# Kernel optimization log

Hardware: AMD Instinct MI355X
Metric: run time of the kernel (lower is better)

The kernel has to match this reference:

```python
"""Hybrid diffusion / flow-matching backbone layer over latent tokens with a context prefix.

Inputs:
  x      (BATCH, SEQ, D_MODEL)      noisy latent tokens (flattened GRID_W-wide grid)
  c      (BATCH, D_MODEL)           per-sample conditioning vector
  ctx    (BATCH, CTX_LEN, D_MODEL)  context token sequence (un-noised prefix)
  c_ctx  (D_MODEL,)                 learned constant modulation vector for context tokens
  + per-layer weights (leading DEPTH axis) and the final RMSNorm gain.
Output:
  (BATCH, SEQ, D_MODEL) latent stream after DEPTH layers and a final RMSNorm.

Each layer: RMSNorm + adaLN modulation -> ONE combined input projection whose columns are
partitioned between (A) a short gated depthwise-conv mixer and (B) bidirectional multi-scale
retention (chunkwise-recurrent form, 2D rotary on latent q/k); each branch has a SiLU gate
path, its own projection to D_MODEL, the two branches are merged by per-channel sigmoid gates
computed from the input, then one output projection and an adaLN-gated residual add.
"""
import jax, jax.numpy as jnp
from jax import lax
import numpy as np

D_MODEL = 1024
BATCH = 4
SEQ = 4096
DEPTH = 1

CTX_LEN = 256
GRID_W = 64
CONV_WIDTH = D_MODEL
CONV_K = 3
RET_HEADS = 8
RET_DV = D_MODEL // RET_HEADS
RET_DK = RET_DV // 2
RET_QK_WIDTH = RET_HEADS * RET_DK
RET_V_WIDTH = RET_HEADS * RET_DV
CHUNK = 128
ROPE_BASE = 10000.0
EPS = 1e-6
IN_WIDTHS = (CONV_WIDTH, CONV_WIDTH, CONV_WIDTH, CONV_WIDTH,
             RET_QK_WIDTH, RET_QK_WIDTH, RET_V_WIDTH, RET_V_WIDTH, D_MODEL, D_MODEL)
SPLIT_POINTS = tuple(int(s) for s in np.cumsum(IN_WIDTHS)[:-1])
IN_WIDTH = int(sum(IN_WIDTHS))


def rmsnorm(x, w):
    x32 = x.astype(jnp.float32)
    y = x32 * lax.rsqrt(jnp.mean(x32 * x32, axis=-1, keepdims=True) + EPS)
    return (y * w.astype(jnp.float32)).astype(x.dtype)


def dwconv_centred(u, w, b):
    L = u.shape[1]
    pad = CONV_K // 2
    up = jnp.pad(u, ((0, 0), (pad, pad), (0, 0)))
    return sum(up[:, j:j + L] * w[j] for j in range(CONV_K)) + b


def to_heads(t, d):
    B_, L, _ = t.shape
    return t.reshape(B_, L, RET_HEADS, d).transpose(0, 2, 1, 3)


def rope2d(t):
    L = t.shape[2]
    rows = L // GRID_W
    row = jnp.repeat(jnp.arange(rows), GRID_W).astype(jnp.float32)
    col = jnp.tile(jnp.arange(GRID_W), rows).astype(jnp.float32)
    nf = RET_DK // 4
    inv = ROPE_BASE ** (-jnp.arange(nf, dtype=jnp.float32) / nf)
    ang = jnp.concatenate([row[:, None] * inv, col[:, None] * inv], axis=-1)
    cos = jnp.cos(ang).astype(t.dtype)
    sin = jnp.sin(ang).astype(t.dtype)
    half = RET_DK // 2
    t1, t2 = t[..., :half], t[..., half:]
    return jnp.concatenate([t1 * cos - t2 * sin, t1 * sin + t2 * cos], axis=-1)


def retention_scan(q, k, v, log_gamma, s0):
    """Chunkwise-recurrent retention, one direction.
    o_n = sum_{m<=n} gamma^{n-m} (q_n . k_m) v_m + gamma^{n+1} q_n S0.
    q, k: (B, H, L, dk); v: (B, H, L, dv); log_gamma: (H,); s0: (B, H, dk, dv)."""
    B_, H, L, dk = q.shape
    dv = v.shape[-1]
    n = L // CHUNK
    qc = q.astype(jnp.float32).reshape(B_, H, n, CHUNK, dk)
    kc = k.astype(jnp.float32).reshape(B_, H, n, CHUNK, dk)
    vc = v.astype(jnp.float32).reshape(B_, H, n, CHUNK, dv)
    idx = jnp.arange(CHUNK, dtype=jnp.float32)
    diff = idx[:, None] - idx[None, :]
    dmask = jnp.where(diff >= 0, jnp.exp(log_gamma[:, None, None] * jnp.maximum(diff, 0.0)), 0.0)
    scores = jnp.einsum('bhnid,bhnjd->bhnij', qc, kc) * dmask[None, :, None]
    inner = jnp.einsum('bhnij,bhnjv->bhniv', scores, vc)
    k_dec = jnp.exp(log_gamma[:, None] * (CHUNK - 1 - idx))
    kv = jnp.einsum('bhnjd,hj,bhnjv->bhndv', kc, k_dec, vc)
    chunk_decay = jnp.exp(log_gamma * CHUNK)[None, :, None, None]

    def step(s, kv_c):
        return chunk_decay * s + kv_c, s

    _, s_prev = lax.scan(step, s0.astype(jnp.float32), jnp.moveaxis(kv, 2, 0))
    s_prev = jnp.moveaxis(s_prev, 0, 2)
    q_dec = jnp.exp(log_gamma[:, None] * (idx + 1.0))
    cross = jnp.einsum('bhnid,hi,bhndv->bhniv', qc, q_dec, s_prev)
    return (inner + cross).reshape(B_, H, L, dv)


def bidir_retention(q, k, v, lg_f, lg_b, s0_f, s0_b):
    o_f = retention_scan(q, k, v, lg_f, s0_f)
    flip = lambda t: t[:, :, ::-1]
    o_b = retention_scan(flip(q), flip(k), flip(v), lg_b, s0_b)
    return o_f + flip(o_b)


def ctx_final_states(k, v, lg_f, lg_b):
    Lc = k.shape[2]
    m = jnp.arange(Lc, dtype=jnp.float32)
    k32 = k.astype(jnp.float32)
    v32 = v.astype(jnp.float32)
    dec_f = jnp.exp(lg_f[:, None] * (Lc - 1 - m))
    dec_b = jnp.exp(lg_b[:, None] * m)
    s_f = jnp.einsum('bhmd,hm,bhmv->bhdv', k32, dec_f, v32)
    s_b = jnp.einsum('bhmd,hm,bhmv->bhdv', k32, dec_b, v32)
    return s_f, s_b


def retention_groupnorm(ret, gn_w, dtype):
    mu = jnp.mean(ret, axis=-1, keepdims=True)
    var = jnp.mean(jnp.square(ret - mu), axis=-1, keepdims=True)
    rn = (ret - mu) * lax.rsqrt(var + EPS)
    B_, H, L, dv = rn.shape
    rn = rn.transpose(0, 2, 1, 3).reshape(B_, L, H * dv)
    return (rn * gn_w.astype(jnp.float32)).astype(dtype)


def split_heads(proj, rotary):
    h, bg, cg, za, q, k, v, zb, ga, gb = jnp.split(proj, SPLIT_POINTS, axis=-1)
    q = to_heads(q, RET_DK)
    k = to_heads(k, RET_DK) * (RET_DK ** -0.5)
    v = to_heads(v, RET_DV)
    if rotary:
        q, k = rope2d(q), rope2d(k)
    return (h, bg, cg, za, zb, ga, gb), (q, k, v)


def merge_branches(parts, ret, conv_w, conv_b, gn_w, w_a, w_b, w_out):
    h, bg, cg, za, zb, ga, gb = parts
    conv_out = dwconv_centred(cg * h, conv_w, conv_b)
    y_a = (jax.nn.silu(za) * bg * conv_out) @ w_a
    ret_n = retention_groupnorm(ret, gn_w, h.dtype)
    y_b = (jax.nn.silu(zb) * ret_n) @ w_b
    return (jax.nn.sigmoid(ga) * y_a + jax.nn.sigmoid(gb) * y_b) @ w_out


def setup_inputs(seed: int = 0) -> dict:
    key = jax.random.key(seed)
    ks = jax.random.split(key, 20)
    f32 = jnp.float32
    nrm = lambda k, shape, s: jax.random.normal(k, shape, f32) * s
    base_gamma = 1.0 - 2.0 ** (-5.0 - np.arange(RET_HEADS, dtype=np.float32))
    base_logit = jnp.asarray(np.log(base_gamma / (1.0 - base_gamma)), f32)
    decay_logit = base_logit[None, None, :] + nrm(ks[10], (DEPTH, 2, RET_HEADS), 0.1)
    return {
        "x": nrm(ks[0], (BATCH, SEQ, D_MODEL), 1.0),
        "c": nrm(ks[1], (BATCH, D_MODEL), 1.0),
        "ctx": nrm(ks[2], (BATCH, CTX_LEN, D_MODEL), 1.0),
        "c_ctx": nrm(ks[3], (D_MODEL,), 1.0),
        "norm_w": 1.0 + nrm(ks[4], (DEPTH, D_MODEL), 0.02),
        "ada_w": nrm(ks[5], (DEPTH, D_MODEL, 3 * D_MODEL), 0.5 * D_MODEL ** -0.5),
        "ada_b": nrm(ks[6], (DEPTH, 3 * D_MODEL), 0.02),
        "w_in": nrm(ks[7], (DEPTH, D_MODEL, IN_WIDTH), D_MODEL ** -0.5),
        "conv_w": nrm(ks[8], (DEPTH, CONV_K, CONV_WIDTH), CONV_K ** -0.5),
        "conv_b": nrm(ks[9], (DEPTH, CONV_WIDTH), 0.02),
        "decay_logit": decay_logit,
        "gn_w": 1.0 + nrm(ks[11], (DEPTH, RET_V_WIDTH), 0.02),
        "w_a": nrm(ks[12], (DEPTH, CONV_WIDTH, D_MODEL), CONV_WIDTH ** -0.5),
        "w_b": nrm(ks[13], (DEPTH, RET_V_WIDTH, D_MODEL), RET_V_WIDTH ** -0.5),
        "w_out": nrm(ks[14], (DEPTH, D_MODEL, D_MODEL), D_MODEL ** -0.5),
        "final_norm_w": 1.0 + nrm(ks[15], (D_MODEL,), 0.02),
    }


def reference(x, c, ctx, c_ctx, norm_w, ada_w, ada_b, w_in, conv_w, conv_b,
              decay_logit, gn_w, w_a, w_b, w_out, final_norm_w):
    for l in range(DEPTH):
        mod_x = jax.nn.silu(c) @ ada_w[l] + ada_b[l]
        sh_x, sc_x, g_x = jnp.split(mod_x[:, None, :], 3, axis=-1)
        mod_c = jax.nn.silu(c_ctx) @ ada_w[l] + ada_b[l]
        sh_c, sc_c, g_c = jnp.split(mod_c, 3, axis=-1)
        xm = rmsnorm(x, norm_w[l]) * (1.0 + sc_x) + sh_x
        cm = rmsnorm(ctx, norm_w[l]) * (1.0 + sc_c) + sh_c
        parts_x, (qx, kx, vx) = split_heads(xm @ w_in[l], rotary=True)
        parts_c, (qc, kc, vc) = split_heads(cm @ w_in[l], rotary=False)
        lg = jax.nn.log_sigmoid(decay_logit[l].astype(jnp.float32))
        s_f, s_b = ctx_final_states(kc, vc, lg[0], lg[1])
        ret_x = bidir_retention(qx, kx, vx, lg[0], lg[1], s_f, s_b)
        y_x = merge_branches(parts_x, ret_x, conv_w[l], conv_b[l], gn_w[l], w_a[l], w_b[l], w_out[l])
        if l < DEPTH - 1:
            zeros = jnp.zeros_like(s_f)
            ret_c = bidir_retention(qc, kc, vc, lg[0], lg[1], zeros, zeros)
            y_c = merge_branches(parts_c, ret_c, conv_w[l], conv_b[l], gn_w[l], w_a[l], w_b[l], w_out[l])
            ctx = ctx + g_c * y_c
        x = x + g_x * y_x
    return rmsnorm(x, final_norm_w)
```

## Files before the change

### kernel.hip

```cpp
#include <hip/hip_runtime.h>
#include <cstdio>
#include <cstdint>

#ifndef MK_LAUNCH_PER_PHASE
#define MK_LAUNCH_PER_PHASE 0
#endif
#ifndef MK_NAIVE_MASK
#define MK_NAIVE_MASK 0x00u
#endif

#ifndef MK_REP_MASK
#define MK_REP_MASK 0u
#endif
#ifndef MK_PHASES
#define MK_PHASES 0x1ff
#endif
#ifndef MK_NAIVE_AVAIL
#define MK_NAIVE_AVAIL 0xffu
#endif
#define DI __device__ __forceinline__
#define LAS __attribute__((address_space(3)))
typedef unsigned short bf16_t;
typedef float f32x4 __attribute__((ext_vector_type(4)));
typedef float f32x2 __attribute__((ext_vector_type(2)));
typedef unsigned u32x4 __attribute__((ext_vector_type(4)));
typedef unsigned u32x2 __attribute__((ext_vector_type(2)));
typedef short bf16x8 __attribute__((ext_vector_type(8)));
typedef short s16x4 __attribute__((ext_vector_type(4)));
typedef short v4i16_t __attribute__((ext_vector_type(4)));

constexpr int NB = 4, SEQ = 4096, DM = 1024, MTOK = NB * SEQ, CTXL = 256, MCTX = NB * CTXL, MALL = MTOK + MCTX;
constexpr int NIN = 9216, NH = 8, DK = 64, DV = 128, CHK = 128, NCHK = SEQ / CHK;
constexpr float EPS = 1e-6f;
constexpr size_t MiB = 1u << 20;
constexpr size_t WS_MOD = 0;
constexpr size_t WS_ROPE = 65536;
constexpr size_t WS_WA = 2 * MiB, WS_WB = 4 * MiB, WS_WOUT = 6 * MiB, WS_WIN = 8 * MiB;
constexpr size_t WS_XM = 26 * MiB;
constexpr size_t WS_KV = 8 * MiB;
constexpr size_t WS_KVC = 40 * MiB;
constexpr size_t WS_RET = 8 * MiB;
constexpr size_t WS_HC = 60 * MiB;
constexpr size_t WS_ST = 60 * MiB;
constexpr size_t WS_MM = 60 * MiB;
constexpr size_t WS_P = 92 * MiB;
constexpr size_t WS_Q = 124 * MiB, WS_K = 140 * MiB, WS_V = 156 * MiB, WS_SZB = 188 * MiB;
constexpr size_t WS_KC = 220 * MiB, WS_VC = 221 * MiB;
constexpr size_t WS_UB = 223 * MiB;
constexpr size_t WS_END = 255 * MiB;
constexpr int LDS_BYTES = 147456;
constexpr int LDS_MISC = 139264;
constexpr size_t WS_BAR = 131072, WS_BAR_BYTES = 65536;
constexpr size_t WS_PCNT = WS_BAR + 16384, WS_SLOTS = 1 * MiB;
constexpr int LDS_TAB = 132096;

DI float bf2f(bf16_t v) { return __uint_as_float((unsigned)v << 16); }
DI float bflo(unsigned w) { return __uint_as_float(w << 16); }
DI float bfhi(unsigned w) { return __uint_as_float(w & 0xffff0000u); }
typedef __bf16 bf16x2_t __attribute__((ext_vector_type(2)));
DI unsigned cvt_pk_bf16(float lo, float hi) { const f32x2 f = {lo, hi}; const bf16x2_t v = __builtin_convertvector(f, bf16x2_t); return __builtin_bit_cast(unsigned, v); }
DI bf16_t f2bf(float f) { return (bf16_t)(cvt_pk_bf16(f, 0.f) & 0xffffu); }
DI float wave_sum(float v) {
#pragma unroll
    for (int o = 1; o < 64; o <<= 1) v += __shfl_xor(v, o);
    return v;
}
struct Tid { int tid, lane, wave; };
DI Tid opaque_tid() { int t = threadIdx.x; asm volatile("" : "+v"(t)); Tid r; r.tid = t; r.lane = t & 63; r.wave = __builtin_amdgcn_readfirstlane(t >> 6); return r; }
DI float siluf(float x) { return x * __builtin_amdgcn_rcpf(1.f + __expf(-x)); }
DI float log2_gamma(const float* decay_logit, int dir, int h) {
    const float x = decay_logit[dir * NH + h];
    const float ls = fminf(x, 0.f) - log1pf(expf(-fabsf(x)));
    return ls * 1.4426950408889634f;
}

namespace pg8 {
constexpr int BM = 256, BK = 64, HALF = 128, HTB = HALF * BK * 2, STAGE_BYTES = 8 * HTB, NXCD = 8, WGM = 8;
DI int lds_byte(int r, int c) { const int st = (r >> 4) * 2 + (c >> 5), rr = r & 15, cc = c & 31, ob = rr * 64 + cc * 2; return st * 1024 + (ob ^ (((ob >> 9) & 1) << 5)); }
DI void stage_rc(int b, int& R, int& C) { const int st = b / 1024, sb = b % 1024, swz = sb ^ (((sb >> 9) & 1) << 5); R = (st >> 1) * 16 + swz / 64; C = (st & 1) * 32 + (swz % 64) / 2; }
DI int perm32(int rho) { const int n = rho >> 4, i = rho & 15; return 8 * (i >> 2) + 4 * n + (i & 3); }
struct Unit { int pm, pn; };
DI void tile_of(int L, int nM, int nN, Unit& u) {
    const int nwg = nM * nN; int wgid = L;
    { const int q = nwg / NXCD, r = nwg % NXCD, xcd = wgid % NXCD, off = wgid / NXCD; wgid = (xcd < r ? xcd * (q + 1) : r * (q + 1) + (xcd - r) * q) + off; }
    const int nig = WGM * nN, gid = wgid / nig, fm = gid * WGM, gsz = (nM - fm) < WGM ? (nM - fm) : WGM;
    u.pm = fm + ((wgid % nig) % gsz); u.pn = (wgid % nig) / gsz;
}
template <int NSEG, class Epi, class Sched>
DI void gemm_phase(LAS unsigned char* lds, const char* const (&Ab)[2], const char* const (&Bb)[2], const Sched& S, const Epi& E) {
    constexpr int K = 1024, NTS = K / BK;
    constexpr int nt = NSEG * NTS;
    const Tid T = opaque_tid();
    const int tid = T.tid, wid = T.wave, lane = T.lane, wr = wid >> 2, wc = wid & 3, fr = lane & 15, fq = lane >> 4;
    unsigned voffA[2], voffB[2];
#pragma unroll
    for (int i = 0; i < 2; ++i) { int R, C; stage_rc(tid * 16 + i * 8192, R, C); const int Rb = (R & ~31) + perm32(R & 31);
        voffA[i] = (unsigned)(R * K + C) * 2u; voffB[i] = (unsigned)(Rb * K + C) * 2u; }
    constexpr size_t kstep = (size_t)(BK * 2);
    constexpr size_t hstep = (size_t)HALF * K * 2;
    constexpr size_t tstep = 2 * hstep;
    const unsigned ldsw = (unsigned)wid * 1024u;
    const int aoff = lds_byte(wr * 64 + fr, fq * 8), boff = lds_byte(wc * 32 + fr, fq * 8);
#define PG8_SA(b, h) (((b) * 2 + (h)) * HTB)
#define PG8_SB(b, h) ((4 + (b) * 2 + (h)) * HTB)
#define PG8_STAGE(bufoff, gbase, voff) do { _Pragma("unroll") for (int _i = 0; _i < 2; ++_i) \
        __builtin_amdgcn_global_load_lds((const unsigned*)((const char*)(gbase) + (voff)[_i]), (LAS unsigned*)(lds + (bufoff) + ldsw + _i * 8192), 16, 0, 0); } while (0)
#define PG8_LDA(dst, b, h) do { _Pragma("unroll") for (int m = 0; m < 4; ++m) _Pragma("unroll") for (int k = 0; k < 2; ++k) dst[m][k] = *(const LAS bf16x8*)(lds + PG8_SA(b, h) + aoff + m * 2048 + k * 1024); } while (0)
#define PG8_LDB(dst, b, h) do { _Pragma("unroll") for (int n = 0; n < 2; ++n) _Pragma("unroll") for (int k = 0; k < 2; ++k) dst[n][k] = *(const LAS bf16x8*)(lds + PG8_SB(b, h) + boff + n * 2048 + k * 1024); } while (0)
#define PG8_MMA(ai, bj, At, Bt) do { __builtin_amdgcn_s_setprio(1); _Pragma("unroll") for (int m = 0; m < 4; ++m) _Pragma("unroll") for (int n = 0; n < 2; ++n) _Pragma("unroll") for (int k = 0; k < 2; ++k) \
        acc[ai][bj][m][n] = __builtin_amdgcn_mfma_f32_16x16x32_bf16(Bt[n][k], At[m][k], acc[ai][bj][m][n], 0, 0, 0); __builtin_amdgcn_s_setprio(0); } while (0)
#define PG8_WAIT_V(n) asm volatile("s_waitcnt vmcnt(" #n ")" ::: "memory")
#define PG8_WAIT_L(n) asm volatile("s_waitcnt lgkmcnt(" #n ")" ::: "memory")
#define PG8_BAR __builtin_amdgcn_s_barrier()
#define PG8_SCHED __builtin_amdgcn_sched_barrier(0)
#define PG8_TA(u, t) (Ab[(t) / NTS] + (size_t)(u).pm * tstep + (size_t)((t) % NTS) * kstep)
#define PG8_TB(u, t) (Bb[(t) / NTS] + (size_t)(u).pn * tstep + (size_t)((t) % NTS) * kstep)
    Unit cur, nxt; int ui = 0;
    if (!S.next(0, cur)) return;
    f32x4 acc[2][2][4][2];
#pragma unroll
    for (int a = 0; a < 2; ++a)
#pragma unroll
        for (int b = 0; b < 2; ++b)
#pragma unroll
            for (int m = 0; m < 4; ++m)
#pragma unroll
                for (int n = 0; n < 2; ++n) acc[a][b][m][n] = (f32x4){0.f, 0.f, 0.f, 0.f};
    bf16x8 At[4][2], B0[2][2], B1[2][2];
    {
        const char* cA = PG8_TA(cur, 0); const char* cB = PG8_TB(cur, 0);
        PG8_STAGE(PG8_SB(0, 0), cB, voffB); PG8_STAGE(PG8_SB(0, 1), cB + hstep, voffB); PG8_STAGE(PG8_SA(0, 0), cA, voffA); PG8_STAGE(PG8_SA(0, 1), cA + hstep, voffA);
        if (wr == 1) PG8_BAR;
        PG8_WAIT_V(2); PG8_BAR;
        PG8_STAGE(PG8_SB(1, 0), cB + kstep, voffB); PG8_STAGE(PG8_SA(1, 0), cA + kstep, voffA); PG8_STAGE(PG8_SB(1, 1), cB + hstep + kstep, voffB);
        PG8_WAIT_V(6); PG8_BAR;
    }
    for (;;) {
        const bool has_next = S.next(ui + 1, nxt);
        const Unit nu = has_next ? nxt : cur;
        for (int t = 0; t < nt; t += 2) {
            if (NSEG == 2 && t == NTS) E.mid(acc, cur, wr, wc, fr, fq);
            const bool last = (t == nt - 2);
            const char* a1 = PG8_TA(cur, t + 1);
            const char* a2 = last ? PG8_TA(nu, 0) : PG8_TA(cur, t + 2); const char* b2 = last ? PG8_TB(nu, 0) : PG8_TB(cur, t + 2);
            const char* a3 = a2 + kstep; const char* b3 = b2 + kstep;
            PG8_LDB(B0, 0, 0); PG8_LDB(B1, 0, 1); PG8_SCHED; PG8_LDA(At, 0, 0); PG8_STAGE(PG8_SA(1, 1), a1 + hstep, voffA);
            PG8_WAIT_V(8); PG8_WAIT_L(0); PG8_BAR; PG8_MMA(0, 0, At, B0); PG8_MMA(0, 1, At, B1); PG8_BAR; PG8_SCHED;
            PG8_LDA(At, 0, 1); PG8_STAGE(PG8_SB(0, 0), b2, voffB); PG8_STAGE(PG8_SB(0, 1), b2 + hstep, voffB); PG8_STAGE(PG8_SA(0, 0), a2, voffA);
            PG8_WAIT_V(8); PG8_WAIT_L(0); PG8_BAR; PG8_MMA(1, 0, At, B0); PG8_MMA(1, 1, At, B1); PG8_BAR; PG8_SCHED;
            PG8_LDB(B0, 1, 0); PG8_LDB(B1, 1, 1); PG8_SCHED; PG8_LDA(At, 1, 0); PG8_STAGE(PG8_SA(0, 1), a2 + hstep, voffA);
            PG8_WAIT_V(8); PG8_WAIT_L(0); PG8_BAR; PG8_MMA(0, 0, At, B0); PG8_MMA(0, 1, At, B1); PG8_BAR; PG8_SCHED;
            PG8_LDA(At, 1, 1); PG8_STAGE(PG8_SB(1, 0), b3, voffB); PG8_STAGE(PG8_SB(1, 1), b3 + hstep, voffB); PG8_STAGE(PG8_SA(1, 0), a3, voffA);
            PG8_WAIT_V(8); PG8_WAIT_L(0); PG8_BAR; PG8_MMA(1, 0, At, B0); PG8_MMA(1, 1, At, B1); PG8_BAR; PG8_SCHED;
        }
        if (wr == 0) PG8_BAR;
        E(acc, cur, wr, wc, fr, fq);
        if (!has_next) break;
#pragma unroll
        for (int a = 0; a < 2; ++a)
#pragma unroll
            for (int b = 0; b < 2; ++b)
#pragma unroll
                for (int m = 0; m < 4; ++m)
#pragma unroll
                    for (int n = 0; n < 2; ++n) acc[a][b][m][n] = (f32x4){0.f, 0.f, 0.f, 0.f};
        cur = nxt; ++ui;
        if (wr == 1) PG8_BAR;
    }
    PG8_WAIT_V(0);
    PG8_BAR;
#undef PG8_SA
#undef PG8_SB
#undef PG8_STAGE
#undef PG8_LDA
#undef PG8_LDB
#undef PG8_MMA
#undef PG8_WAIT_V
#undef PG8_WAIT_L
#undef PG8_BAR
#undef PG8_SCHED
#undef PG8_TA
#undef PG8_TB
}
}


#define XB_TMO      128
#define XB_XCNT(j)  (256  + 64 * (j))
#define XB_XSUB(j)  (1280 + 64 * (j))
#define XB_XGEN(j)  (2304 + 64 * (j))
#define XB_TOP      3328
#define XB_TOPGEN   3392
#define XCD_BAR_WORDS 3456
#define XB_SPIN_CAP (1u << 18)
DI unsigned xb_ld(unsigned* p)              { return __hip_atomic_load(p, __ATOMIC_RELAXED, __HIP_MEMORY_SCOPE_AGENT); }
DI unsigned xb_add(unsigned* p, unsigned v) { return __hip_atomic_fetch_add(p, v, __ATOMIC_RELAXED, __HIP_MEMORY_SCOPE_AGENT); }
DI unsigned xb_xcc_id() { return (unsigned)__builtin_amdgcn_s_getreg((3 << 11) | 20) & 0xFu; }
#define XB_SPIN(cond, bar) do { unsigned _sp = 0; while (cond) { __builtin_amdgcn_s_sleep(1); \
    if ((++_sp & 255u) == 0u) { if (xb_ld(&(bar)[XB_TMO])) break; if (_sp > XB_SPIN_CAP) { atomicAdd(&(bar)[XB_TMO], 1u); break; } } } } while (0)
struct XcdBarrier { unsigned* bar; unsigned x; volatile LAS unsigned* st; };
DI XcdBarrier xcd_barrier_post(unsigned* bar, volatile LAS unsigned* st) {
    XcdBarrier b; b.bar = bar; b.x = xb_xcc_id(); b.st = st;
    if (threadIdx.x == 0) (void)xb_add(&bar[XB_XCNT(b.x)], 1u);
    return b;
}
DI void xcd_barrier_complete(unsigned* bar, unsigned x, unsigned& nloc, unsigned& nx) {
    const unsigned G = gridDim.x * gridDim.y * gridDim.z;
    unsigned sum, cnt, mine, sp = 0u;
    for (;;) {
        sum = 0u; cnt = 0u; mine = 0u;
#pragma unroll
        for (unsigned j = 0; j < 16; ++j) { const unsigned c = xb_ld(&bar[XB_XCNT(j)]); sum += c; cnt += (c > 0u) ? 1u : 0u; mine = (j == x) ? c : mine; }
        if (sum == G) break;
        __builtin_amdgcn_s_sleep(1);
        if ((++sp & 255u) == 0u) { if (xb_ld(&bar[XB_TMO])) break; if (sp > XB_SPIN_CAP) { atomicAdd(&bar[XB_TMO], 1u); break; } }
    }
    nloc = mine > 0u ? mine : 1u; nx = cnt > 0u ? cnt : 1u;
}
DI void xcd_barrier(const XcdBarrier& b) {
    asm volatile("s_waitcnt vmcnt(0)" ::: "memory");
    __syncthreads();
    if (threadIdx.x == 0) {
        unsigned* bar = b.bar;
        __builtin_amdgcn_s_waitcnt(0);
        unsigned nloc = b.st[0], nx = b.st[1];
        if (nloc == 0u) { xcd_barrier_complete(bar, b.x, nloc, nx); b.st[0] = nloc; b.st[1] = nx; }
        const unsigned old = xb_add(&bar[XB_XSUB(b.x)], 1u);
        const unsigned gen = old / nloc;
        if (old + 1u == (gen + 1u) * nloc) {
            __builtin_amdgcn_fence(__ATOMIC_RELEASE, "agent");
            asm volatile("s_waitcnt vmcnt(0)" ::: "memory");
            const unsigned og = xb_add(&bar[XB_TOP], 1u);
            const unsigned tg = og / nx;
            if (og + 1u == (tg + 1u) * nx) xb_add(&bar[XB_TOPGEN], 1u);
            else XB_SPIN(xb_ld(&bar[XB_TOPGEN]) == tg, bar);
            __builtin_amdgcn_fence(__ATOMIC_ACQUIRE, "agent");
            xb_add(&bar[XB_XGEN(b.x)], 1u);
            asm volatile("s_waitcnt vmcnt(0)" ::: "memory");
        } else {
            XB_SPIN(xb_ld(&bar[XB_XGEN(b.x)]) == gen, bar);
            __builtin_amdgcn_fence(__ATOMIC_ACQUIRE, "agent");
            asm volatile("s_waitcnt vmcnt(0)" ::: "memory");
        }
    }
    __syncthreads();
}

struct Args { const float* in[16]; float* out; unsigned char* ws; int ph_lo, ph_hi; unsigned naive; int pad; };
struct Ctx {
    LAS unsigned char* lds;
    const float *x, *c, *ctx, *c_ctx, *norm_w, *ada_w, *ada_b, *w_in, *conv_w, *conv_b, *decay_logit, *gn_w, *w_a, *w_b, *w_out, *final_w;
    float* out; unsigned char* ws;
    float* MOD; f32x2* ROPE;
    bf16_t *WA, *WB, *WOUT, *WIN, *XM, *KV, *KVC, *HC, *ST, *MM, *P, *Q, *K, *V, *SZB, *KC, *VC, *UB, *R, *SGB;
    float* RET;
};

DI int win_dest(int o) {
    if (o < 4096) { const int g = o >> 10, ch = o & 1023; return 256 * (ch >> 6) + 64 * g + (ch & 63); }
    if (o < 5120) { const int qk = (o - 4096) >> 9, oo = (o - 4096) & 511, head = oo >> 6, i = oo & 63, t = head >> 2, hh = head & 3;
        return 256 * (16 + 2 * qk + t) + (i < 32 ? 32 * hh + i : 128 + 32 * hh + (i - 32)); }
    if (o < 7168) return o;
    { const int gs = (o - 7168) >> 10, ch = (o - 7168) & 1023; return 256 * (28 + (ch >> 7)) + 128 * gs + (ch & 127); }
}
DI void p0_transpose_item(const float* W, int K, int N, bf16_t* WT, bool permute, LAS float* scr, int item, int lane) {
    const int nblk = N / 32, kb = item / nblk, nb = item % nblk, k0 = 64 * kb, n0 = 32 * nb;
#pragma unroll 8
    for (int i = 0; i < 32; ++i) { const int kk = 2 * i + (lane >> 5); scr[kk * 33 + (lane & 31)] = W[(size_t)(k0 + kk) * N + n0 + (lane & 31)]; }
    asm volatile("s_waitcnt lgkmcnt(0)" ::: "memory");
    const int c = lane & 7; const int d0 = permute ? win_dest(n0) : n0;
#pragma unroll
    for (int j = 0; j < 4; ++j) { const int n = (lane >> 3) + 8 * j; const LAS float* s = scr + (8 * c) * 33 + n;
        u32x4 o; o.x = cvt_pk_bf16(s[0 * 33], s[1 * 33]); o.y = cvt_pk_bf16(s[2 * 33], s[3 * 33]); o.z = cvt_pk_bf16(s[4 * 33], s[5 * 33]); o.w = cvt_pk_bf16(s[6 * 33], s[7 * 33]);
        *(u32x4*)(WT + (size_t)(d0 + n) * K + k0 + 8 * c) = o; }
    asm volatile("s_waitcnt lgkmcnt(0)" ::: "memory");
}
DI void p0_prologue(const Ctx& F) {
    const Tid T = opaque_tid();
    if (blockIdx.x < 48) {
        LAS float* red = (LAS float*)F.lds;
        const int n0 = 64 * blockIdx.x, k0 = 128 * T.wave;
        float a[5] = {0.f, 0.f, 0.f, 0.f, 0.f};
#pragma unroll 8
        for (int k = 0; k < 128; ++k) {
            const float w = F.ada_w[(size_t)(k0 + k) * 3072 + n0 + T.lane];
#pragma unroll
            for (int v = 0; v < 5; ++v) { const float cv = v < 4 ? F.c[v * 1024 + k0 + k] : F.c_ctx[k0 + k]; a[v] += siluf(cv) * w; }
        }
#pragma unroll
        for (int v = 0; v < 5; ++v) red[(T.wave * 5 + v) * 64 + T.lane] = a[v];
        __syncthreads();
        if (T.tid < 320) { const int v = T.tid >> 6, l = T.tid & 63; float s = F.ada_b[n0 + l];
#pragma unroll
            for (int w = 0; w < 8; ++w) s += red[(w * 5 + v) * 64 + l];
            F.MOD[v * 3072 + n0 + l] = s; }
        __syncthreads();
    }
    if (blockIdx.x == 48) {
        for (int e = T.tid; e < 1024; e += 512) { const int p = e >> 4, f = e & 15; const float inv = powf(10000.f, -(float)f / 16.f); const float ang = (float)p * inv;
            F.ROPE[e] = (f32x2){cosf(ang), sinf(ang)}; }
    }
    LAS float* scr = (LAS float*)(F.lds + T.wave * 16384);
    const int gw = blockIdx.x * 8 + T.wave, NGW = gridDim.x * 8;
    constexpr int I_IN = 16 * (NIN / 32), I_SQ = 16 * 32;
    for (int it = gw; it < I_IN + 3 * I_SQ; it += NGW) {
        int r = it;
        if (r < I_IN) { p0_transpose_item(F.w_in, 1024, NIN, F.WIN, true, scr, r, T.lane); continue; } r -= I_IN;
        if (r < I_SQ) { p0_transpose_item(F.w_a, 1024, 1024, F.WA, false, scr, r, T.lane); continue; } r -= I_SQ;
        if (r < I_SQ) { p0_transpose_item(F.w_b, 1024, 1024, F.WB, false, scr, r, T.lane); continue; } r -= I_SQ;
        p0_transpose_item(F.w_out, 1024, 1024, F.WOUT, false, scr, r, T.lane);
    }
}
DI void p1_rows(const Ctx& F) {
    const Tid T = opaque_tid();
    const int gw = blockIdx.x * 8 + T.wave, NGW = gridDim.x * 8;
    for (int m = gw; m < MALL; m += NGW) {
        const float* xr; int mb;
        if (m < MTOK) { xr = F.x + (size_t)m * DM; mb = m >> 12; } else { xr = F.ctx + (size_t)(m - MTOK) * DM; mb = 4; }
        f32x4 v[4]; float ss = 0.f;
#pragma unroll
        for (int j = 0; j < 4; ++j) { v[j] = ((const f32x4*)xr)[T.lane + 64 * j]; ss += (v[j].x * v[j].x + v[j].y * v[j].y) + (v[j].z * v[j].z + v[j].w * v[j].w); }
        const float rstd = 1.0f / sqrtf(wave_sum(ss) * (1.f / DM) + EPS);
        const float* mod = F.MOD + mb * 3072;
#pragma unroll
        for (int j = 0; j < 4; ++j) { const int col = 4 * (T.lane + 64 * j);
            const f32x4 w = *(const f32x4*)(F.norm_w + col), sh = *(const f32x4*)(mod + col), sc = *(const f32x4*)(mod + 1024 + col);
            const f32x4 y = (v[j] * rstd * w) * (sc + 1.0f) + sh;
            u32x2 o; o.x = cvt_pk_bf16(y.x, y.y); o.y = cvt_pk_bf16(y.z, y.w);
            *(u32x2*)(F.XM + (size_t)m * DM + col) = o; }
    }
}
struct Sched1 {
    int G, c;
    DI bool next(int i, pg8::Unit& u) const {
        const int L = i * G + c;
        if (L < 64 * 36) { pg8::tile_of(L, 64, 36, u); return true; }
        const int e = L - 64 * 36; if (e >= 24) return false;
        u.pm = 64 + e / 6; u.pn = 18 + e % 6; return true;
    }
};
struct Epi1 {
    unsigned char* ws; bf16_t *R, *SGB; const f32x2* rope;
    DI void mid(f32x4 (&)[2][2][4][2], const pg8::Unit&, int, int, int, int) const {}
    DI void operator()(const f32x4 (&acc)[2][2][4][2], const pg8::Unit& u, int wr, int wc, int fr, int fq) const {
        const int pn = u.pn, row0 = u.pm * 256 + wr * 64 + fr, x0 = wc * 32 + 8 * fq;
        const bool isctx = u.pm >= 64;
        if (pn < 16) {
            bf16_t* dst = (bf16_t*)(ws + (wc < 2 ? WS_HC : WS_P)) + 64 * pn + (x0 & 63);
#pragma unroll
            for (int ai = 0; ai < 2; ++ai)
#pragma unroll
                for (int m = 0; m < 4; ++m) { const size_t row = row0 + ai * 128 + m * 16;
                    f32x4 o[2];
#pragma unroll
                    for (int n = 0; n < 2; ++n) { const f32x4 a = acc[ai][0][m][n], b = acc[ai][1][m][n];
                        if (wc < 2) o[n] = a * b;
                        else { o[n].x = a.x * siluf(b.x); o[n].y = a.y * siluf(b.y); o[n].z = a.z * siluf(b.z); o[n].w = a.w * siluf(b.w); } }
                    u32x4 w; w.x = cvt_pk_bf16(o[0].x, o[0].y); w.y = cvt_pk_bf16(o[0].z, o[0].w); w.z = cvt_pk_bf16(o[1].x, o[1].y); w.w = cvt_pk_bf16(o[1].z, o[1].w);
                    *(u32x4*)(dst + row * 1024) = w; }
        } else if (pn < 20) {
            const int t = (pn - 16) & 1, isk = (pn - 16) >> 1, head = 4 * t + wc, i0 = 8 * fq;
            const float scale = isk ? 0.125f : 1.0f;
            bf16_t* base = (bf16_t*)(ws + (isk ? (isctx ? WS_KC : WS_K) : WS_Q));
#pragma unroll
            for (int ai = 0; ai < 2; ++ai)
#pragma unroll
                for (int m = 0; m < 4; ++m) { const int row = row0 + ai * 128 + m * 16; const int orow = isctx ? row - MTOK : row;
                    const int pos = row & 4095, pidx = (fq < 2) ? (pos >> 6) : (pos & 63);
                    const f32x2* rp = rope + pidx * 16 + (fq & 1) * 8;
                    float o1[8], o2[8];
#pragma unroll
                    for (int e = 0; e < 8; ++e) { f32x2 cs = rp[e]; if (isctx) cs = (f32x2){1.f, 0.f};
                        const float t1 = acc[ai][0][m][e >> 2][e & 3], t2 = acc[ai][1][m][e >> 2][e & 3];
                        o1[e] = (t1 * cs.x - t2 * cs.y) * scale; o2[e] = (t1 * cs.y + t2 * cs.x) * scale; }
                    u32x4 w1, w2; w1.x = cvt_pk_bf16(o1[0], o1[1]); w1.y = cvt_pk_bf16(o1[2], o1[3]); w1.z = cvt_pk_bf16(o1[4], o1[5]); w1.w = cvt_pk_bf16(o1[6], o1[7]);
                    w2.x = cvt_pk_bf16(o2[0], o2[1]); w2.y = cvt_pk_bf16(o2[2], o2[3]); w2.z = cvt_pk_bf16(o2[4], o2[5]); w2.w = cvt_pk_bf16(o2[6], o2[7]);
                    bf16_t* d = base + (size_t)orow * 512 + head * 64 + i0;
                    *(u32x4*)d = w1; *(u32x4*)(d + 32) = w2; }
        } else if (pn < 28) {
            const bool isz = pn >= 24;
            bf16_t* base = (bf16_t*)(ws + (isz ? WS_SZB : (isctx ? WS_VC : WS_V)));
            const int colt = 256 * (pn - (isz ? 24 : 20)) + x0;
#pragma unroll
            for (int ai = 0; ai < 2; ++ai)
#pragma unroll
                for (int m = 0; m < 4; ++m) { const int row = row0 + ai * 128 + m * 16; const int orow = isctx ? row - MTOK : row;
#pragma unroll
                    for (int bj = 0; bj < 2; ++bj) { f32x4 a = acc[ai][bj][m][0], b = acc[ai][bj][m][1];
                        if (isz) { a.x = siluf(a.x); a.y = siluf(a.y); a.z = siluf(a.z); a.w = siluf(a.w); b.x = siluf(b.x); b.y = siluf(b.y); b.z = siluf(b.z); b.w = siluf(b.w); }
                        u32x4 w; w.x = cvt_pk_bf16(a.x, a.y); w.y = cvt_pk_bf16(a.z, a.w); w.z = cvt_pk_bf16(b.x, b.y); w.w = cvt_pk_bf16(b.z, b.w);
                        *(u32x4*)(base + (size_t)orow * 1024 + colt + bj * 128) = w; } }
        } else {
            const int col = 128 * (pn - 28) + x0;
#pragma unroll
            for (int ai = 0; ai < 2; ++ai)
#pragma unroll
                for (int m = 0; m < 4; ++m) { const size_t row = row0 + ai * 128 + m * 16;
                    float rr[8], sg[8];
#pragma unroll
                    for (int e = 0; e < 8; ++e) { const float ga = acc[ai][0][m][e >> 2][e & 3], gb = acc[ai][1][m][e >> 2][e & 3];
                        const float ea = __expf(-ga), eb = __expf(-gb); sg[e] = 1.f / (1.f + eb); rr[e] = (1.f + eb) / (1.f + ea); }
                    u32x4 w1, w2; w1.x = cvt_pk_bf16(rr[0], rr[1]); w1.y = cvt_pk_bf16(rr[2], rr[3]); w1.z = cvt_pk_bf16(rr[4], rr[5]); w1.w = cvt_pk_bf16(rr[6], rr[7]);
                    w2.x = cvt_pk_bf16(sg[0], sg[1]); w2.y = cvt_pk_bf16(sg[2], sg[3]); w2.z = cvt_pk_bf16(sg[4], sg[5]); w2.w = cvt_pk_bf16(sg[6], sg[7]);
                    *(u32x4*)(R + row * 1024 + col) = w1; *(u32x4*)(SGB + row * 1024 + col) = w2; }
        }
    }
};
DI void n2_inproj(const Ctx& F) {
    const Tid T = opaque_tid();
    const size_t NT = (size_t)gridDim.x * 512, gt = (size_t)blockIdx.x * 512 + T.tid;
    for (size_t idx = gt; idx < (size_t)(MALL / 4) * 1024; idx += NT) {
        const int ch = (int)(idx & 1023), t0 = (int)(idx >> 10) * 4;
        const bool doqk = ch < 512 && (ch & 63) < 32;
        float a[12][4];
#pragma unroll
        for (int o = 0; o < 12; ++o)
#pragma unroll
            for (int j = 0; j < 4; ++j) a[o][j] = 0.f;
        for (int k = 0; k < 1024; ++k) {
            const float* wr = F.w_in + (size_t)k * NIN;
            float xv[4];
#pragma unroll
            for (int j = 0; j < 4; ++j) xv[j] = bf2f(F.XM[(size_t)(t0 + j) * 1024 + k]);
            float w[12];
            w[0] = wr[ch]; w[1] = wr[1024 + ch]; w[2] = wr[2048 + ch]; w[3] = wr[3072 + ch]; w[4] = wr[5120 + ch]; w[5] = wr[6144 + ch]; w[6] = wr[7168 + ch]; w[7] = wr[8192 + ch];
            if (doqk) { w[8] = wr[4096 + ch]; w[9] = wr[4096 + ch + 32]; w[10] = wr[4608 + ch]; w[11] = wr[4608 + ch + 32]; } else { w[8] = w[9] = w[10] = w[11] = 0.f; }
#pragma unroll
            for (int o = 0; o < 12; ++o)
#pragma unroll
                for (int j = 0; j < 4; ++j) a[o][j] += xv[j] * w[o];
        }
#pragma unroll
        for (int j = 0; j < 4; ++j) { const int t = t0 + j;
            if (t < MTOK) {
                const size_t o = (size_t)t * 1024 + ch;
                F.HC[o] = f2bf(a[2][j] * a[0][j]); F.P[o] = f2bf(siluf(a[3][j]) * a[1][j]); F.V[o] = f2bf(a[4][j]); F.SZB[o] = f2bf(siluf(a[5][j]));
                const float sga = 1.f / (1.f + __expf(-a[6][j])), sgb = 1.f / (1.f + __expf(-a[7][j]));
                F.R[o] = f2bf(sga / sgb); F.SGB[o] = f2bf(sgb);
                if (doqk) { const int i = ch & 63, pos = t & 4095; const int pidx = i < 16 ? (pos >> 6) : (pos & 63); const f32x2 cs = F.ROPE[pidx * 16 + (i & 15)];
                    const size_t q = (size_t)t * 512 + ch;
                    F.Q[q] = f2bf(a[8][j] * cs.x - a[9][j] * cs.y); F.Q[q + 32] = f2bf(a[8][j] * cs.y + a[9][j] * cs.x);
                    F.K[q] = f2bf((a[10][j] * cs.x - a[11][j] * cs.y) * 0.125f); F.K[q + 32] = f2bf((a[10][j] * cs.y + a[11][j] * cs.x) * 0.125f); }
            } else {
                const int tc = t - MTOK;
                F.VC[(size_t)tc * 1024 + ch] = f2bf(a[4][j]);
                if (doqk) { F.KC[(size_t)tc * 512 + ch] = f2bf(a[10][j] * 0.125f); F.KC[(size_t)tc * 512 + ch + 32] = f2bf(a[11][j] * 0.125f); }
            }
        }
    }
}
DI bf16x8 tr2(const LAS unsigned char* p, int delta) {
    const s16x4 lo = __builtin_bit_cast(s16x4, __builtin_amdgcn_ds_read_tr16_b64_v4i16((LAS v4i16_t*)p));
    const s16x4 hi = __builtin_bit_cast(s16x4, __builtin_amdgcn_ds_read_tr16_b64_v4i16((LAS v4i16_t*)(p + delta)));
    return __builtin_shufflevector(lo, hi, 0, 1, 2, 3, 4, 5, 6, 7);
}
DI u32x4 scale8(u32x4 w, float s) {
    u32x4 o; o.x = cvt_pk_bf16(bflo(w.x) * s, bfhi(w.x) * s); o.y = cvt_pk_bf16(bflo(w.y) * s, bfhi(w.y) * s); o.z = cvt_pk_bf16(bflo(w.z) * s, bfhi(w.z) * s); o.w = cvt_pk_bf16(bflo(w.w) * s, bfhi(w.w) * s); return o;
}
DI void p3_kv(const Ctx& F) {
    const Tid T = opaque_tid();
    LAS unsigned char* KFI = F.lds; LAS unsigned char* KBI = F.lds + 20480; LAS unsigned char* VI = F.lds + 40960;
    const int tid = T.tid, lane = T.lane, w = T.wave, g = lane >> 4, q = (lane & 15) >> 2, p = lane & 3;
    for (int it = blockIdx.x; it < 1024 + 64; it += gridDim.x) {
        int bh; const bf16_t *kp, *vp; bf16_t *of, *ob;
        if (it < 1024) { bh = it >> 5; const int c = it & 31; const size_t tok0 = (size_t)(bh >> 3) * SEQ + c * CHK;
            kp = (const bf16_t*)(F.ws + WS_K) + tok0 * 512 + (bh & 7) * 64; vp = (const bf16_t*)(F.ws + WS_V) + tok0 * 1024 + (bh & 7) * 128;
            of = (bf16_t*)(F.ws + WS_KV) + ((size_t)(0 * 32 + bh) * 32 + c) * 8192; ob = (bf16_t*)(F.ws + WS_KV) + ((size_t)(1 * 32 + bh) * 32 + c) * 8192; }
        else { const int e = it - 1024; bh = e >> 1; const int cc = e & 1; const size_t tok0 = (size_t)(bh >> 3) * CTXL + cc * CHK;
            kp = (const bf16_t*)(F.ws + WS_KC) + tok0 * 512 + (bh & 7) * 64; vp = (const bf16_t*)(F.ws + WS_VC) + tok0 * 1024 + (bh & 7) * 128;
            of = (bf16_t*)(F.ws + WS_KVC) + ((size_t)(0 * 32 + bh) * 2 + cc) * 8192; ob = (bf16_t*)(F.ws + WS_KVC) + ((size_t)(1 * 32 + bh) * 2 + cc) * 8192; }
        const float l2f = log2_gamma(F.decay_logit, 0, bh & 7), l2b = log2_gamma(F.decay_logit, 1, bh & 7);
        { const int row = tid >> 2, seg = tid & 3;
            const u32x4 k0 = *(const u32x4*)(kp + (size_t)row * 512 + seg * 16), k1 = *(const u32x4*)(kp + (size_t)row * 512 + seg * 16 + 8);
            const float df = exp2f(l2f * (float)(127 - row)), db = exp2f(l2b * (float)row);
            *(LAS u32x4*)(KFI + row * 160 + seg * 32) = scale8(k0, df); *(LAS u32x4*)(KFI + row * 160 + seg * 32 + 16) = scale8(k1, df);
            *(LAS u32x4*)(KBI + row * 160 + seg * 32) = scale8(k0, db); *(LAS u32x4*)(KBI + row * 160 + seg * 32 + 16) = scale8(k1, db);
#pragma unroll
            for (int i = 0; i < 4; ++i) *(LAS u32x4*)(VI + row * 288 + seg * 64 + 16 * i) = *(const u32x4*)(vp + (size_t)row * 1024 + seg * 32 + 8 * i);
        }
        __syncthreads();
        f32x4 acc[2][4];
#pragma unroll
        for (int d = 0; d < 2; ++d)
#pragma unroll
            for (int nb = 0; nb < 4; ++nb) acc[d][nb] = (f32x4){0.f, 0.f, 0.f, 0.f};
#pragma unroll
        for (int s = 0; s < 4; ++s) {
            const bf16x8 a = tr2(VI + (32 * s + 8 * g + q) * 288 + (16 * w + 4 * p) * 2, 4 * 288);
#pragma unroll
            for (int nb = 0; nb < 4; ++nb) {
                const bf16x8 bfw = tr2(KFI + (32 * s + 8 * g + q) * 160 + (16 * nb + 4 * p) * 2, 4 * 160);
                const bf16x8 bbw = tr2(KBI + (32 * s + 8 * g + q) * 160 + (16 * nb + 4 * p) * 2, 4 * 160);
                acc[0][nb] = __builtin_amdgcn_mfma_f32_16x16x32_bf16(a, bfw, acc[0][nb], 0, 0, 0);
                acc[1][nb] = __builtin_amdgcn_mfma_f32_16x16x32_bf16(a, bbw, acc[1][nb], 0, 0, 0);
            }
        }
#pragma unroll
        for (int nb = 0; nb < 4; ++nb)
#pragma unroll
            for (int r = 0; r < 4; ++r) { const int o = (16 * w + 4 * g + r) * 64 + 16 * nb + (lane & 15);
                of[o] = f2bf(acc[0][nb][r]); ob[o] = f2bf(acc[1][nb][r]); }
        __syncthreads();
    }
}
DI void p3_ua(const Ctx& F) {
    const Tid T = opaque_tid();
    const size_t NT = (size_t)gridDim.x * 512, gt = (size_t)blockIdx.x * 512 + T.tid;
    for (size_t idx = gt; idx < (size_t)MTOK * 128; idx += NT) {
        const int t = (int)(idx >> 7), c8 = (int)(idx & 127) * 8, pos = t & 4095;
        const bf16_t* hp = F.HC + (size_t)t * 1024 + c8;
        const u32x4 z = (u32x4){0u, 0u, 0u, 0u};
        const u32x4 h0 = pos > 0 ? *(const u32x4*)(hp - 1024) : z, h1 = *(const u32x4*)hp, h2 = pos < SEQ - 1 ? *(const u32x4*)(hp + 1024) : z;
        const u32x4 pv = *(const u32x4*)(F.P + (size_t)t * 1024 + c8);
        float o[8];
#pragma unroll
        for (int e = 0; e < 8; ++e) { const unsigned a = h0[e >> 1], b = h1[e >> 1], c = h2[e >> 1], pp = pv[e >> 1];
            const float x0 = (e & 1) ? bfhi(a) : bflo(a), x1 = (e & 1) ? bfhi(b) : bflo(b), x2 = (e & 1) ? bfhi(c) : bflo(c), pf = (e & 1) ? bfhi(pp) : bflo(pp);
            const float cv = F.conv_w[c8 + e] * x0 + F.conv_w[1024 + c8 + e] * x1 + F.conv_w[2048 + c8 + e] * x2 + F.conv_b[c8 + e];
            o[e] = pf * cv; }
        u32x4 w; w.x = cvt_pk_bf16(o[0], o[1]); w.y = cvt_pk_bf16(o[2], o[3]); w.z = cvt_pk_bf16(o[4], o[5]); w.w = cvt_pk_bf16(o[6], o[7]);
        *(u32x4*)(F.P + (size_t)t * 1024 + c8) = w;
    }
}
DI void p4_scan(const Ctx& F) {
    const Tid T = opaque_tid();
    const size_t NT = (size_t)gridDim.x * 512, gt = (size_t)blockIdx.x * 512 + T.tid;
    for (size_t idx = gt; idx < (size_t)2 * 32 * 4096; idx += NT) {
        const int e2 = (int)(idx & 4095), bh = (int)(idx >> 12) & 31, dir = (int)(idx >> 17);
        const float g = exp2f(log2_gamma(F.decay_logit, dir, bh & 7) * 128.f);
        const unsigned* kvc = (const unsigned*)(F.KVC + ((size_t)(dir * 32 + bh) * 2) * 8192) + e2;
        const unsigned* kv = (const unsigned*)(F.KV + ((size_t)(dir * 32 + bh) * 32) * 8192) + e2;
        unsigned* st = (unsigned*)(F.ST + ((size_t)(dir * 32 + bh) * 32) * 8192) + e2;
        const unsigned c0 = kvc[0], c1 = kvc[4096];
        float s0, s1;
        if (dir == 0) { s0 = g * bflo(c0) + bflo(c1); s1 = g * bfhi(c0) + bfhi(c1); } else { s0 = bflo(c0) + g * bflo(c1); s1 = bfhi(c0) + g * bfhi(c1); }
#pragma unroll 8
        for (int i = 0; i < 32; ++i) { const int c = dir == 0 ? i : 31 - i;
            const unsigned v = kv[(size_t)c * 4096];
            st[(size_t)c * 4096] = cvt_pk_bf16(s0, s1);
            s0 = g * s0 + bflo(v); s1 = g * s1 + bfhi(v); }
    }
}
DI void n4_recurrence(const Ctx& F) {
    const Tid T = opaque_tid();
    const int gw = blockIdx.x * 8 + T.wave, NGW = gridDim.x * 8, d = T.lane;
    for (int task = gw; task < 32 * 128; task += NGW) {
        const int bh = task >> 7, v = task & 127, b = bh >> 3, h = bh & 7;
        const float gf = exp2f(log2_gamma(F.decay_logit, 0, h)), gb = exp2f(log2_gamma(F.decay_logit, 1, h));
        float s = 0.f;
        for (int m = 0; m < CTXL; ++m) { const size_t t = (size_t)b * CTXL + m; s = gf * s + bf2f(F.KC[t * 512 + h * 64 + d]) * bf2f(F.VC[t * 1024 + h * 128 + v]); }
        const float sF = s; s = 0.f;
        for (int m = CTXL - 1; m >= 0; --m) { const size_t t = (size_t)b * CTXL + m; s = gb * s + bf2f(F.KC[t * 512 + h * 64 + d]) * bf2f(F.VC[t * 1024 + h * 128 + v]); }
        const float sB = s;
        s = sF;
        for (int n = 0; n < SEQ; ++n) { const size_t t = (size_t)b * SEQ + n; s = gf * s + bf2f(F.K[t * 512 + h * 64 + d]) * bf2f(F.V[t * 1024 + h * 128 + v]);
            const float o = wave_sum(bf2f(F.Q[t * 512 + h * 64 + d]) * s); if (d == 0) F.RET[t * 1024 + h * 128 + v] = o; }
        s = sB;
        for (int n = SEQ - 1; n >= 0; --n) { const size_t t = (size_t)b * SEQ + n; s = gb * s + bf2f(F.K[t * 512 + h * 64 + d]) * bf2f(F.V[t * 1024 + h * 128 + v]);
            const float o = wave_sum(bf2f(F.Q[t * 512 + h * 64 + d]) * s); if (d == 0) F.RET[t * 1024 + h * 128 + v] += o; }
    }
}
DI void n5_groupnorm(const Ctx& F) {
    const Tid T = opaque_tid();
    const int gw = blockIdx.x * 8 + T.wave, NGW = gridDim.x * 8;
    for (int task = gw; task < MTOK * NH; task += NGW) {
        const int t = task >> 3, h = task & 7; const size_t o = (size_t)t * 1024 + h * 128 + 2 * T.lane;
        const float a = F.RET[o], b = F.RET[o + 1];
        const float mu = wave_sum(a + b) * (1.f / 128.f); const float da = a - mu, db = b - mu;
        const float var = wave_sum(da * da + db * db) * (1.f / 128.f); const float rstd = 1.0f / sqrtf(var + EPS);
        const float ra = da * rstd * F.gn_w[h * 128 + 2 * T.lane], rb = db * rstd * F.gn_w[h * 128 + 2 * T.lane + 1];
        *(unsigned*)(F.UB + o) = cvt_pk_bf16(bf2f(F.SZB[o]) * ra, bf2f(F.SZB[o + 1]) * rb);
    }
}
DI void p5_ret(const Ctx& F) {
    const Tid T = opaque_tid();
    LAS unsigned char* KI = F.lds; LAS unsigned char* VI = F.lds + 20480; LAS unsigned char* SF = F.lds + 57344; LAS unsigned char* SB = F.lds + 75776;
    const int tid = T.tid, lane = T.lane, w = T.wave, g = lane >> 4, q = (lane & 15) >> 2, p = lane & 3, l15 = lane & 15;
    for (int it = blockIdx.x; it < 1024; it += gridDim.x) {
        const int bh = it >> 5, c = it & 31, h = bh & 7; const size_t tok0 = (size_t)(bh >> 3) * SEQ + c * CHK;
        const bf16_t* kp = F.K + tok0 * 512 + h * 64; const bf16_t* vp = F.V + tok0 * 1024 + h * 128; const bf16_t* qp = F.Q + tok0 * 512 + h * 64;
        const bf16_t* stf = F.ST + ((size_t)(0 * 32 + bh) * 32 + c) * 8192; const bf16_t* stb = F.ST + ((size_t)(1 * 32 + bh) * 32 + c) * 8192;
        const float l2f = log2_gamma(F.decay_logit, 0, h), l2b = log2_gamma(F.decay_logit, 1, h);
        { const int row = tid >> 2, seg = tid & 3;
#pragma unroll
            for (int i = 0; i < 2; ++i) *(LAS u32x4*)(KI + row * 160 + seg * 32 + 16 * i) = *(const u32x4*)(kp + (size_t)row * 512 + seg * 16 + 8 * i);
#pragma unroll
            for (int i = 0; i < 4; ++i) *(LAS u32x4*)(VI + row * 288 + seg * 64 + 16 * i) = *(const u32x4*)(vp + (size_t)row * 1024 + seg * 32 + 8 * i);
#pragma unroll
            for (int i = 0; i < 2; ++i) { *(LAS u32x4*)(SF + row * 144 + seg * 32 + 16 * i) = *(const u32x4*)(stf + row * 64 + seg * 16 + 8 * i);
                *(LAS u32x4*)(SB + row * 144 + seg * 32 + 16 * i) = *(const u32x4*)(stb + row * 64 + seg * 16 + 8 * i); }
        }
        const int il = 16 * w + l15;
        bf16x8 qf[2];
#pragma unroll
        for (int ks = 0; ks < 2; ++ks) qf[ks] = *(const bf16x8*)(qp + (size_t)il * 512 + 32 * ks + 8 * g);
        __syncthreads();
        f32x4 accS[8];
#pragma unroll
        for (int jb = 0; jb < 8; ++jb) { accS[jb] = (f32x4){0.f, 0.f, 0.f, 0.f};
#pragma unroll
            for (int ks = 0; ks < 2; ++ks) { const bf16x8 kf = *(const LAS bf16x8*)(KI + (16 * jb + l15) * 160 + (32 * ks + 8 * g) * 2);
                accS[jb] = __builtin_amdgcn_mfma_f32_16x16x32_bf16(kf, qf[ks], accS[jb], 0, 0, 0); } }
        bf16x8 pf[4];
#pragma unroll
        for (int s = 0; s < 4; ++s) { float pv[8];
#pragma unroll
            for (int e = 0; e < 8; ++e) { const int jb = 2 * s + (e >> 2), r = e & 3, j = 16 * jb + 4 * g + r, df = il - j;
                float mk = 0.f; if (df >= 0) mk += exp2f(l2f * (float)df); if (df <= 0) mk += exp2f(l2b * (float)(-df));
                pv[e] = accS[jb][r] * mk; }
            u32x4 pw; pw.x = cvt_pk_bf16(pv[0], pv[1]); pw.y = cvt_pk_bf16(pv[2], pv[3]); pw.z = cvt_pk_bf16(pv[4], pv[5]); pw.w = cvt_pk_bf16(pv[6], pv[7]);
            pf[s] = __builtin_bit_cast(bf16x8, pw); }
        const float decf = exp2f(l2f * (float)(il + 1)), decb = exp2f(l2b * (float)(128 - il));
        f32x4 accO[8];
#pragma unroll
        for (int vb = 0; vb < 8; ++vb) { f32x4 o = (f32x4){0.f, 0.f, 0.f, 0.f};
#pragma unroll
            for (int s = 0; s < 4; ++s) { const bf16x8 vf = tr2(VI + (32 * s + 4 * g + q) * 288 + (16 * vb + 4 * p) * 2, 16 * 288);
                o = __builtin_amdgcn_mfma_f32_16x16x32_bf16(vf, pf[s], o, 0, 0, 0); }
            f32x4 tf = (f32x4){0.f, 0.f, 0.f, 0.f}, tb = (f32x4){0.f, 0.f, 0.f, 0.f};
#pragma unroll
            for (int ks = 0; ks < 2; ++ks) { const bf16x8 sf = *(const LAS bf16x8*)(SF + (16 * vb + l15) * 144 + (32 * ks + 8 * g) * 2);
                const bf16x8 sb = *(const LAS bf16x8*)(SB + (16 * vb + l15) * 144 + (32 * ks + 8 * g) * 2);
                tf = __builtin_amdgcn_mfma_f32_16x16x32_bf16(sf, qf[ks], tf, 0, 0, 0); tb = __builtin_amdgcn_mfma_f32_16x16x32_bf16(sb, qf[ks], tb, 0, 0, 0); }
            accO[vb] = o + tf * decf + tb * decb; __builtin_amdgcn_sched_barrier(0); }
        float sm = 0.f;
#pragma unroll
        for (int vb = 0; vb < 8; ++vb) sm += (accO[vb].x + accO[vb].y) + (accO[vb].z + accO[vb].w);
        sm += __shfl_xor(sm, 16); sm += __shfl_xor(sm, 32);
        const float mu = sm * (1.f / 128.f); float sq = 0.f;
#pragma unroll
        for (int vb = 0; vb < 8; ++vb) { accO[vb] = accO[vb] - mu; sq += (accO[vb].x * accO[vb].x + accO[vb].y * accO[vb].y) + (accO[vb].z * accO[vb].z + accO[vb].w * accO[vb].w); }
        sq += __shfl_xor(sq, 16); sq += __shfl_xor(sq, 32);
        const float rstd = 1.0f / sqrtf(sq * (1.f / 128.f) + EPS);
        __syncthreads();
#pragma unroll
        for (int vb = 0; vb < 8; ++vb) { const f32x4 gw = *(const f32x4*)(F.gn_w + h * 128 + 16 * vb + 4 * g); const f32x4 o = accO[vb] * rstd * gw;
            u32x2 ow; ow.x = cvt_pk_bf16(o.x, o.y); ow.y = cvt_pk_bf16(o.z, o.w);
            *(LAS u32x2*)(VI + il * 288 + (16 * vb + 4 * g) * 2) = ow; }
        __syncthreads();
        { const int row = tid >> 2, seg = tid & 3; const size_t go = (tok0 + row) * 1024 + h * 128 + seg * 32;
#pragma unroll
            for (int i = 0; i < 4; ++i) { const u32x4 o = *(const LAS u32x4*)(VI + row * 288 + seg * 64 + 16 * i); const u32x4 z = *(const u32x4*)(F.SZB + go + 8 * i);
                u32x4 r; r.x = cvt_pk_bf16(bflo(o.x) * bflo(z.x), bfhi(o.x) * bfhi(z.x)); r.y = cvt_pk_bf16(bflo(o.y) * bflo(z.y), bfhi(o.y) * bfhi(z.y));
                r.z = cvt_pk_bf16(bflo(o.z) * bflo(z.z), bfhi(o.z) * bfhi(z.z)); r.w = cvt_pk_bf16(bflo(o.w) * bflo(z.w), bfhi(o.w) * bfhi(z.w));
                *(u32x4*)(F.UB + go + 8 * i) = r; } }
        __syncthreads();
    }
}
struct SchedSq { int G, c; DI bool next(int i, pg8::Unit& u) const { const int L = i * G + c; if (L >= 256) return false; pg8::tile_of(L, 64, 4, u); return true; } };
struct EpiAB {
    const bf16_t* R; const bf16_t* SGB; bf16_t* MM;
    DI void mid(f32x4 (&acc)[2][2][4][2], const pg8::Unit& u, int wr, int wc, int fr, int fq) const { apply<false>(acc, u, wr, wc, fr, fq); }
    DI void operator()(const f32x4 (&acc)[2][2][4][2], const pg8::Unit& u, int wr, int wc, int fr, int fq) const { apply<true>(const_cast<f32x4 (&)[2][2][4][2]>(acc), u, wr, wc, fr, fq); }
    template <bool FIN> DI void apply(f32x4 (&acc)[2][2][4][2], const pg8::Unit& u, int wr, int wc, int fr, int fq) const {
        const bf16_t* src = FIN ? SGB : R;
        const size_t base = (size_t)(u.pm * 256 + wr * 64 + fr) * 1024 + u.pn * 256 + wc * 32 + 8 * fq;
#pragma unroll
        for (int am = 0; am < 4; ++am) { const int ai = am >> 1;
            u32x4 gv[4][2];
#pragma unroll
            for (int m = 2 * (am & 1); m < 2 * (am & 1) + 2; ++m)
#pragma unroll
                for (int bj = 0; bj < 2; ++bj) gv[m][bj] = *(const u32x4*)(src + base + (size_t)(ai * 128 + m * 16) * 1024 + bj * 128);
#pragma unroll
            for (int m = 2 * (am & 1); m < 2 * (am & 1) + 2; ++m)
#pragma unroll
                for (int bj = 0; bj < 2; ++bj) { const u32x4 gq = gv[m][bj];
                    f32x4 a = acc[ai][bj][m][0], b = acc[ai][bj][m][1];
                    a.x *= bflo(gq.x); a.y *= bfhi(gq.x); a.z *= bflo(gq.y); a.w *= bfhi(gq.y); b.x *= bflo(gq.z); b.y *= bfhi(gq.z); b.z *= bflo(gq.w); b.w *= bfhi(gq.w);
                    if (FIN) { u32x4 w; w.x = cvt_pk_bf16(a.x, a.y); w.y = cvt_pk_bf16(a.z, a.w); w.z = cvt_pk_bf16(b.x, b.y); w.w = cvt_pk_bf16(b.z, b.w);
                        *(u32x4*)(MM + base + (size_t)(ai * 128 + m * 16) * 1024 + bj * 128) = w; }
                    else { acc[ai][bj][m][0] = a; acc[ai][bj][m][1] = b; } }
            asm volatile("" ::: "memory");
        }
    }
};
struct EpiOut {
    const float* x; const float* MOD; float* out;
    DI void mid(f32x4 (&)[2][2][4][2], const pg8::Unit&, int, int, int, int) const {}
    DI void operator()(const f32x4 (&acc)[2][2][4][2], const pg8::Unit& u, int wr, int wc, int fr, int fq) const {
        const int col0 = u.pn * 256 + wc * 32 + 8 * fq; const float* gp = MOD + (u.pm >> 4) * 3072 + 2048 + col0;
        f32x4 gx[2][2];
#pragma unroll
        for (int bj = 0; bj < 2; ++bj)
#pragma unroll
            for (int n = 0; n < 2; ++n) gx[bj][n] = *(const f32x4*)(gp + bj * 128 + 4 * n);
#pragma unroll
        for (int ai = 0; ai < 2; ++ai)
#pragma unroll
            for (int m = 0; m < 4; ++m) { const size_t off = (size_t)(u.pm * 256 + ai * 128 + wr * 64 + m * 16 + fr) * 1024 + col0;
#pragma unroll
                for (int bj = 0; bj < 2; ++bj)
#pragma unroll
                    for (int n = 0; n < 2; ++n) { const f32x4 xv = *(const f32x4*)(x + off + bj * 128 + 4 * n); *(f32x4*)(out + off + bj * 128 + 4 * n) = xv + gx[bj][n] * acc[ai][bj][m][n]; }
                if (m & 1) asm volatile("" ::: "memory"); }
    }
};
struct EpiOutNorm {
    const float* x; const float* MOD; float* out; const float* fw; float* slots; unsigned* cnt; LAS float* tab;
    DI void mid(f32x4 (&)[2][2][4][2], const pg8::Unit&, int, int, int, int) const {}
    DI void operator()(const f32x4 (&acc_)[2][2][4][2], const pg8::Unit& u, int wr, int wc, int fr, int fq) const {
        f32x4 (&acc)[2][2][4][2] = const_cast<f32x4 (&)[2][2][4][2]>(acc_);
        const int col0 = u.pn * 256 + wc * 32 + 8 * fq; const float* gp = MOD + (u.pm >> 4) * 3072 + 2048 + col0;
        f32x4 gx[2][2];
#pragma unroll
        for (int bj = 0; bj < 2; ++bj)
#pragma unroll
            for (int n = 0; n < 2; ++n) gx[bj][n] = *(const f32x4*)(gp + bj * 128 + 4 * n);
#pragma unroll
        for (int ai = 0; ai < 2; ++ai)
#pragma unroll
            for (int m = 0; m < 4; ++m) { const int row = u.pm * 256 + ai * 128 + wr * 64 + m * 16 + fr; const size_t off = (size_t)row * 1024 + col0; float ss = 0.f;
#pragma unroll
                for (int bj = 0; bj < 2; ++bj)
#pragma unroll
                    for (int n = 0; n < 2; ++n) { const f32x4 xv = *(const f32x4*)(x + off + bj * 128 + 4 * n); const f32x4 v = xv + gx[bj][n] * acc[ai][bj][m][n]; acc[ai][bj][m][n] = v;
                        ss += (v.x * v.x + v.y * v.y) + (v.z * v.z + v.w * v.w); }
                ss += __shfl_xor(ss, 16); ss += __shfl_xor(ss, 32);
                if (fq == 0) __hip_atomic_store(slots + (size_t)row * 16 + u.pn * 4 + wc, ss, __ATOMIC_RELAXED, __HIP_MEMORY_SCOPE_AGENT);
                if (m & 1) asm volatile("" ::: "memory"); }
        asm volatile("s_waitcnt vmcnt(0)" ::: "memory");
        __syncthreads();
        if (threadIdx.x == 0) {
            unsigned* c = cnt + 64 * u.pm;
            __hip_atomic_fetch_add(c, 1u, __ATOMIC_RELAXED, __HIP_MEMORY_SCOPE_AGENT);
            unsigned sp = 0;
            while (__hip_atomic_load(c, __ATOMIC_RELAXED, __HIP_MEMORY_SCOPE_AGENT) < 4u) { __builtin_amdgcn_s_sleep(1); if (++sp > (1u << 22)) break; }
            __builtin_amdgcn_fence(__ATOMIC_ACQUIRE, "agent");
            asm volatile("s_waitcnt vmcnt(0)" ::: "memory");
        }
        __syncthreads();
        { const int t = threadIdx.x, row = t >> 1, half = t & 1; const float* sp = slots + (size_t)(u.pm * 256 + row) * 16 + half * 8; float s = 0.f;
#pragma unroll
            for (int j = 0; j < 8; ++j) s += __hip_atomic_load(sp + j, __ATOMIC_RELAXED, __HIP_MEMORY_SCOPE_AGENT);
            s += __shfl_xor(s, 1);
            if (half == 0) tab[row] = 1.0f / sqrtf(s * (1.f / 1024.f) + EPS); }
        __syncthreads();
        f32x4 fv[2][2];
#pragma unroll
        for (int bj = 0; bj < 2; ++bj)
#pragma unroll
            for (int n = 0; n < 2; ++n) fv[bj][n] = *(const f32x4*)(fw + col0 + bj * 128 + 4 * n);
#pragma unroll
        for (int ai = 0; ai < 2; ++ai)
#pragma unroll
            for (int m = 0; m < 4; ++m) { const int rl = ai * 128 + wr * 64 + m * 16 + fr; const float r = tab[rl]; const size_t off = (size_t)(u.pm * 256 + rl) * 1024 + col0;
#pragma unroll
                for (int bj = 0; bj < 2; ++bj)
#pragma unroll
                    for (int n = 0; n < 2; ++n) *(f32x4*)(out + off + bj * 128 + 4 * n) = acc[ai][bj][m][n] * r * fv[bj][n]; }
    }
};
DI void n6_ab(const Ctx& F) {
    const Tid T = opaque_tid();
    const size_t NT = (size_t)gridDim.x * 512, gt = (size_t)blockIdx.x * 512 + T.tid;
    for (size_t idx = gt; idx < (size_t)(MTOK / 4) * 1024; idx += NT) {
        const int n = (int)(idx & 1023), t0 = (int)(idx >> 10) * 4; float ya[4] = {0.f, 0.f, 0.f, 0.f}, yb[4] = {0.f, 0.f, 0.f, 0.f};
        for (int k = 0; k < 1024; ++k) { const float wa = F.w_a[(size_t)k * 1024 + n], wb = F.w_b[(size_t)k * 1024 + n];
#pragma unroll
            for (int j = 0; j < 4; ++j) { ya[j] += bf2f(F.P[(size_t)(t0 + j) * 1024 + k]) * wa; yb[j] += bf2f(F.UB[(size_t)(t0 + j) * 1024 + k]) * wb; } }
#pragma unroll
        for (int j = 0; j < 4; ++j) { const size_t o = (size_t)(t0 + j) * 1024 + n; const float sgb = bf2f(F.SGB[o]), sga = bf2f(F.R[o]) * sgb; F.MM[o] = f2bf(sga * ya[j] + sgb * yb[j]); }
    }
}
DI void n7_out(const Ctx& F) {
    const Tid T = opaque_tid();
    const size_t NT = (size_t)gridDim.x * 512, gt = (size_t)blockIdx.x * 512 + T.tid;
    for (size_t idx = gt; idx < (size_t)(MTOK / 4) * 1024; idx += NT) {
        const int n = (int)(idx & 1023), t0 = (int)(idx >> 10) * 4; float y[4] = {0.f, 0.f, 0.f, 0.f};
        for (int k = 0; k < 1024; ++k) { const float w = F.w_out[(size_t)k * 1024 + n];
#pragma unroll
            for (int j = 0; j < 4; ++j) y[j] += bf2f(F.MM[(size_t)(t0 + j) * 1024 + k]) * w; }
#pragma unroll
        for (int j = 0; j < 4; ++j) { const size_t o = (size_t)(t0 + j) * 1024 + n; F.out[o] = F.x[o] + F.MOD[((t0 + j) >> 12) * 3072 + 2048 + n] * y[j]; }
    }
}
DI void p8_final(const Ctx& F) {
    const Tid T = opaque_tid();
    const int gw = blockIdx.x * 8 + T.wave, NGW = gridDim.x * 8;
    for (int m = gw; m < MTOK; m += NGW) {
        f32x4* xr = (f32x4*)(F.out + (size_t)m * DM);
        f32x4 v[4]; float ss = 0.f;
#pragma unroll
        for (int j = 0; j < 4; ++j) { v[j] = xr[T.lane + 64 * j]; ss += (v[j].x * v[j].x + v[j].y * v[j].y) + (v[j].z * v[j].z + v[j].w * v[j].w); }
        const float rstd = 1.0f / sqrtf(wave_sum(ss) * (1.f / DM) + EPS);
#pragma unroll
        for (int j = 0; j < 4; ++j) { const f32x4 w = *(const f32x4*)(F.final_w + 4 * (T.lane + 64 * j)); xr[T.lane + 64 * j] = v[j] * rstd * w; }
    }
}

constexpr int NPH = 9;
__global__ void __launch_bounds__(512, 2) fwd_kernel(Args args) {
    extern __shared__ __attribute__((aligned(16))) unsigned char lds_raw[];
    Ctx F;
    F.lds = (LAS unsigned char*)lds_raw;
    if (threadIdx.x < 16) ((LAS unsigned*)(F.lds + LDS_MISC))[threadIdx.x] = 0u;
    __syncthreads();
    const XcdBarrier bar = xcd_barrier_post((unsigned*)(args.ws + WS_BAR), (volatile LAS unsigned*)(F.lds + LDS_MISC));
    F.x = args.in[0]; F.c = args.in[1]; F.ctx = args.in[2]; F.c_ctx = args.in[3]; F.norm_w = args.in[4]; F.ada_w = args.in[5]; F.ada_b = args.in[6]; F.w_in = args.in[7];
    F.conv_w = args.in[8]; F.conv_b = args.in[9]; F.decay_logit = args.in[10]; F.gn_w = args.in[11]; F.w_a = args.in[12]; F.w_b = args.in[13]; F.w_out = args.in[14]; F.final_w = args.in[15];
    F.out = args.out; unsigned char* ws = args.ws; F.ws = ws;
    F.MOD = (float*)(ws + WS_MOD); F.ROPE = (f32x2*)(ws + WS_ROPE);
    F.WA = (bf16_t*)(ws + WS_WA); F.WB = (bf16_t*)(ws + WS_WB); F.WOUT = (bf16_t*)(ws + WS_WOUT); F.WIN = (bf16_t*)(ws + WS_WIN); F.XM = (bf16_t*)(ws + WS_XM);
    F.KV = (bf16_t*)(ws + WS_KV); F.KVC = (bf16_t*)(ws + WS_KVC); F.HC = (bf16_t*)(ws + WS_HC); F.ST = (bf16_t*)(ws + WS_ST); F.MM = (bf16_t*)(ws + WS_MM);
    F.P = (bf16_t*)(ws + WS_P); F.Q = (bf16_t*)(ws + WS_Q); F.K = (bf16_t*)(ws + WS_K); F.V = (bf16_t*)(ws + WS_V); F.SZB = (bf16_t*)(ws + WS_SZB);
    F.KC = (bf16_t*)(ws + WS_KC); F.VC = (bf16_t*)(ws + WS_VC); F.UB = (bf16_t*)(ws + WS_UB);
    F.R = (bf16_t*)args.out; F.SGB = (bf16_t*)args.out + (size_t)MTOK * DM;
    F.RET = (float*)(ws + WS_RET);
    const int lo = args.ph_lo, hi = args.ph_hi; const unsigned naive = args.naive;
#define IN(k) (lo <= (k) && (k) < hi && ((MK_PHASES >> (k)) & 1))
#define NAIVE(k) (((naive & MK_NAIVE_AVAIL) >> (k)) & 1u)
#define SEAM(k) do { if (IN(k) && IN((k) + 1)) xcd_barrier(bar); } while (0)
#define REP(k) for (int rep_ = 0; rep_ < 1 + (int)((MK_REP_MASK >> (k)) & 1u); ++rep_)
    if (IN(0)) REP(0) { p0_prologue(F); } SEAM(0);
    if (IN(1)) REP(1) { p1_rows(F); } SEAM(1);
    if (IN(2)) REP(2) {
        if (NAIVE(2)) n2_inproj(F);
        else { const char* const Ab[2] = {(const char*)F.XM, (const char*)F.XM}; const char* const Bb[2] = {(const char*)F.WIN, (const char*)F.WIN};
            Sched1 S{(int)gridDim.x, (int)blockIdx.x}; Epi1 E{F.ws, F.R, F.SGB, F.ROPE};
            pg8::gemm_phase<1, Epi1, Sched1>(F.lds, Ab, Bb, S, E); }
    } SEAM(2);
    if (IN(3)) { REP(3) { if (!NAIVE(3)) p3_kv(F); } p3_ua(F); } SEAM(3);
    if (IN(4)) REP(4) { if (NAIVE(4)) n4_recurrence(F); else p4_scan(F); } SEAM(4);
    if (IN(5)) REP(5) { if (NAIVE(5)) n5_groupnorm(F); else p5_ret(F); } SEAM(5);
    if (IN(6)) REP(6) {
        if (NAIVE(6)) n6_ab(F);
        else { const char* const Ab[2] = {(const char*)F.P, (const char*)F.UB}; const char* const Bb[2] = {(const char*)F.WA, (const char*)F.WB};
            SchedSq S{(int)gridDim.x, (int)blockIdx.x}; EpiAB E{F.R, F.SGB, F.MM};
            pg8::gemm_phase<2, EpiAB, SchedSq>(F.lds, Ab, Bb, S, E); }
    } SEAM(6);
    if (IN(7)) REP(7) {
        if (NAIVE(7)) n7_out(F);
        else { const char* const Ab[2] = {(const char*)F.MM, (const char*)F.MM}; const char* const Bb[2] = {(const char*)F.WOUT, (const char*)F.WOUT};
            SchedSq S{(int)gridDim.x, (int)blockIdx.x};
            EpiOutNorm E{F.x, F.MOD, F.out, F.final_w, (float*)(F.ws + WS_SLOTS), (unsigned*)(F.ws + WS_PCNT), (LAS float*)(F.lds + LDS_TAB)};
            pg8::gemm_phase<1, EpiOutNorm, SchedSq>(F.lds, Ab, Bb, S, E); }
    }
    if (NAIVE(7)) { SEAM(7); if (IN(8)) { p8_final(F); } }
#undef IN
#undef NAIVE
#undef SEAM
}

extern "C" void kernel_launch(void* const* d_in, const int* in_sizes, int n_in, void* d_out, int out_size, void* d_ws, size_t ws_size, hipStream_t stream) {
    static int grid = 0;
    if (grid == 0) {
        if (n_in != 16 || out_size != MTOK * DM || ws_size < WS_END) { fprintf(stderr, "kernel_launch: unexpected shapes (n_in %d out %d ws %zu)\n", n_in, out_size, ws_size); grid = -1; return; }
        int dev = 0, cus = 0, per_cu = 0;
        hipGetDevice(&dev); hipDeviceGetAttribute(&cus, hipDeviceAttributeMultiprocessorCount, dev);
        hipFuncSetAttribute((const void*)fwd_kernel, hipFuncAttributeMaxDynamicSharedMemorySize, LDS_BYTES);
        hipOccupancyMaxActiveBlocksPerMultiprocessor(&per_cu, (const void*)fwd_kernel, 512, LDS_BYTES);
        if (per_cu < 1) { fprintf(stderr, "kernel_launch: occupancy query says %d blocks/CU\n", per_cu); per_cu = 1; }
        grid = cus;
        (void)hipGetLastError();
    }
    if (grid < 0) return;
    Args a{};
    for (int i = 0; i < 16; ++i) a.in[i] = (const float*)d_in[i];
    a.out = (float*)d_out; a.ws = (unsigned char*)d_ws; a.naive = MK_NAIVE_MASK;
    hipMemsetAsync((unsigned char*)d_ws + WS_BAR, 0, WS_BAR_BYTES, stream);
#if MK_LAUNCH_PER_PHASE
    for (int ph = 0; ph < NPH; ++ph) { a.ph_lo = ph; a.ph_hi = ph + 1; hipLaunchKernelGGL(fwd_kernel, dim3(grid), dim3(512), LDS_BYTES, stream, a); }
#else
    a.ph_lo = 0; a.ph_hi = NPH;
    hipLaunchKernelGGL(fwd_kernel, dim3(grid), dim3(512), LDS_BYTES, stream, a);
#endif
}
```

Measured before the change: 644.7 us.

## Overlap context GEMM with KV, decouple context state, prefetch chunks in retention

```diff
diff --git a/kernel.hip b/kernel.hip
--- a/kernel.hip
+++ b/kernel.hip
@@ -37,7 +37,7 @@
 constexpr size_t WS_ROPE = 65536;
 constexpr size_t WS_WA = 2 * MiB, WS_WB = 4 * MiB, WS_WOUT = 6 * MiB, WS_WIN = 8 * MiB;
 constexpr size_t WS_XM = 26 * MiB;
-constexpr size_t WS_KV = 8 * MiB;
+constexpr size_t WS_KV = 223 * MiB;
 constexpr size_t WS_KVC = 40 * MiB;
 constexpr size_t WS_RET = 8 * MiB;
 constexpr size_t WS_HC = 60 * MiB;
@@ -91,7 +91,7 @@
     constexpr int K = 1024, NTS = K / BK;
     constexpr int nt = NSEG * NTS;
     const Tid T = opaque_tid();
-    const int tid = T.tid, wid = T.wave, lane = T.lane, wr = wid >> 2, wc = wid & 3, fr = lane & 15, fq = lane >> 4;
+    const int tid = T.tid, wid = T.wave, lane = T.lane, wr = wid >> 2, wc = (wid & 3) ^ (wr << 1), fr = lane & 15, fq = lane >> 4;
     unsigned voffA[2], voffB[2];
 #pragma unroll
     for (int i = 0; i < 2; ++i) { int R, C; stage_rc(tid * 16 + i * 8192, R, C); const int Rb = (R & ~31) + perm32(R & 31);
@@ -253,7 +253,7 @@
     float* out; unsigned char* ws;
     float* MOD; f32x2* ROPE;
     bf16_t *WA, *WB, *WOUT, *WIN, *XM, *KV, *KVC, *HC, *ST, *MM, *P, *Q, *K, *V, *SZB, *KC, *VC, *UB, *R, *SGB;
-    float* RET;
+    float* RET; float* S0;
 };
 
 DI int win_dest(int o) {
@@ -332,12 +332,11 @@
 }
 struct Sched1 {
     int G, c;
-    DI bool next(int i, pg8::Unit& u) const {
-        const int L = i * G + c;
-        if (L < 64 * 36) { pg8::tile_of(L, 64, 36, u); return true; }
-        const int e = L - 64 * 36; if (e >= 24) return false;
-        u.pm = 64 + e / 6; u.pn = 18 + e % 6; return true;
-    }
+    DI bool next(int i, pg8::Unit& u) const { const int L = i * G + c; if (L >= 64 * 36) return false; pg8::tile_of(L, 64, 36, u); return true; }
+};
+struct SchedCtx {
+    int c;
+    DI bool next(int i, pg8::Unit& u) const { if (i > 0 || c >= 24) return false; u.pm = 64 + c / 6; u.pn = 18 + c % 6; return true; }
 };
 struct Epi1 {
     unsigned char* ws; bf16_t *R, *SGB; const f32x2* rope;
@@ -387,7 +386,6 @@
                 for (int m = 0; m < 4; ++m) { const int row = row0 + ai * 128 + m * 16; const int orow = isctx ? row - MTOK : row;
 #pragma unroll
                     for (int bj = 0; bj < 2; ++bj) { f32x4 a = acc[ai][bj][m][0], b = acc[ai][bj][m][1];
-                        if (isz) { a.x = siluf(a.x); a.y = siluf(a.y); a.z = siluf(a.z); a.w = siluf(a.w); b.x = siluf(b.x); b.y = siluf(b.y); b.z = siluf(b.z); b.w = siluf(b.w); }
                         u32x4 w; w.x = cvt_pk_bf16(a.x, a.y); w.y = cvt_pk_bf16(a.z, a.w); w.z = cvt_pk_bf16(b.x, b.y); w.w = cvt_pk_bf16(b.z, b.w);
                         *(u32x4*)(base + (size_t)orow * 1024 + colt + bj * 128) = w; } }
         } else {
@@ -434,7 +432,7 @@
         for (int j = 0; j < 4; ++j) { const int t = t0 + j;
             if (t < MTOK) {
                 const size_t o = (size_t)t * 1024 + ch;
-                F.HC[o] = f2bf(a[2][j] * a[0][j]); F.P[o] = f2bf(siluf(a[3][j]) * a[1][j]); F.V[o] = f2bf(a[4][j]); F.SZB[o] = f2bf(siluf(a[5][j]));
+                F.HC[o] = f2bf(a[2][j] * a[0][j]); F.P[o] = f2bf(siluf(a[3][j]) * a[1][j]); F.V[o] = f2bf(a[4][j]); F.SZB[o] = f2bf(a[5][j]);
                 const float sga = 1.f / (1.f + __expf(-a[6][j])), sgb = 1.f / (1.f + __expf(-a[7][j]));
                 F.R[o] = f2bf(sga / sgb); F.SGB[o] = f2bf(sgb);
                 if (doqk) { const int i = ch & 63, pos = t & 4095; const int pidx = i < 16 ? (pos >> 6) : (pos & 63); const f32x2 cs = F.ROPE[pidx * 16 + (i & 15)];
@@ -457,55 +455,93 @@
 DI u32x4 scale8(u32x4 w, float s) {
     u32x4 o; o.x = cvt_pk_bf16(bflo(w.x) * s, bfhi(w.x) * s); o.y = cvt_pk_bf16(bflo(w.y) * s, bfhi(w.y) * s); o.z = cvt_pk_bf16(bflo(w.z) * s, bfhi(w.z) * s); o.w = cvt_pk_bf16(bflo(w.w) * s, bfhi(w.w) * s); return o;
 }
-DI void p3_kv(const Ctx& F) {
+DI void p3_kv(const Ctx& F, int it0, int it1, int stride) {
     const Tid T = opaque_tid();
     LAS unsigned char* KFI = F.lds; LAS unsigned char* KBI = F.lds + 20480; LAS unsigned char* VI = F.lds + 40960;
     const int tid = T.tid, lane = T.lane, w = T.wave, g = lane >> 4, q = (lane & 15) >> 2, p = lane & 3;
-    for (int it = blockIdx.x; it < 1024 + 64; it += gridDim.x) {
-        int bh; const bf16_t *kp, *vp; bf16_t *of, *ob;
-        if (it < 1024) { bh = it >> 5; const int c = it & 31; const size_t tok0 = (size_t)(bh >> 3) * SEQ + c * CHK;
-            kp = (const bf16_t*)(F.ws + WS_K) + tok0 * 512 + (bh & 7) * 64; vp = (const bf16_t*)(F.ws + WS_V) + tok0 * 1024 + (bh & 7) * 128;
-            of = (bf16_t*)(F.ws + WS_KV) + ((size_t)(0 * 32 + bh) * 32 + c) * 8192; ob = (bf16_t*)(F.ws + WS_KV) + ((size_t)(1 * 32 + bh) * 32 + c) * 8192; }
-        else { const int e = it - 1024; bh = e >> 1; const int cc = e & 1; const size_t tok0 = (size_t)(bh >> 3) * CTXL + cc * CHK;
-            kp = (const bf16_t*)(F.ws + WS_KC) + tok0 * 512 + (bh & 7) * 64; vp = (const bf16_t*)(F.ws + WS_VC) + tok0 * 1024 + (bh & 7) * 128;
-            of = (bf16_t*)(F.ws + WS_KVC) + ((size_t)(0 * 32 + bh) * 2 + cc) * 8192; ob = (bf16_t*)(F.ws + WS_KVC) + ((size_t)(1 * 32 + bh) * 2 + cc) * 8192; }
+    const int row = tid >> 2, seg = tid & 3;
+    u32x4 pk[2], pv[4];
+    auto prefetch = [&](int it) { const int bh = it >> 5, c = it & 31; const size_t tok0 = (size_t)(bh >> 3) * SEQ + c * CHK;
+        const bf16_t* kp = F.K + tok0 * 512 + (bh & 7) * 64; const bf16_t* vp = F.V + tok0 * 1024 + (bh & 7) * 128;
+        pk[0] = *(const u32x4*)(kp + (size_t)row * 512 + seg * 16); pk[1] = *(const u32x4*)(kp + (size_t)row * 512 + seg * 16 + 8);
+#pragma unroll
+        for (int i = 0; i < 4; ++i) pv[i] = *(const u32x4*)(vp + (size_t)row * 1024 + seg * 32 + 8 * i); };
+    if (it0 < it1) prefetch(it0);
+    for (int it = it0; it < it1; it += stride) {
+        const int bh = it >> 5, c = it & 31;
         const float l2f = log2_gamma(F.decay_logit, 0, bh & 7), l2b = log2_gamma(F.decay_logit, 1, bh & 7);
-        { const int row = tid >> 2, seg = tid & 3;
-            const u32x4 k0 = *(const u32x4*)(kp + (size_t)row * 512 + seg * 16), k1 = *(const u32x4*)(kp + (size_t)row * 512 + seg * 16 + 8);
-            const float df = exp2f(l2f * (float)(127 - row)), db = exp2f(l2b * (float)row);
-            *(LAS u32x4*)(KFI + row * 160 + seg * 32) = scale8(k0, df); *(LAS u32x4*)(KFI + row * 160 + seg * 32 + 16) = scale8(k1, df);
-            *(LAS u32x4*)(KBI + row * 160 + seg * 32) = scale8(k0, db); *(LAS u32x4*)(KBI + row * 160 + seg * 32 + 16) = scale8(k1, db);
-#pragma unroll
-            for (int i = 0; i < 4; ++i) *(LAS u32x4*)(VI + row * 288 + seg * 64 + 16 * i) = *(const u32x4*)(vp + (size_t)row * 1024 + seg * 32 + 8 * i);
-        }
+        { const float df = __builtin_amdgcn_exp2f(l2f * (float)(127 - row)), db = __builtin_amdgcn_exp2f(l2b * (float)row);
+            *(LAS u32x4*)(KFI + row * 160 + seg * 32) = scale8(pk[0], df); *(LAS u32x4*)(KFI + row * 160 + seg * 32 + 16) = scale8(pk[1], df);
+            *(LAS u32x4*)(KBI + row * 160 + seg * 32) = scale8(pk[0], db); *(LAS u32x4*)(KBI + row * 160 + seg * 32 + 16) = scale8(pk[1], db);
+#pragma unroll
+            for (int i = 0; i < 4; ++i) *(LAS u32x4*)(VI + row * 288 + seg * 64 + 16 * i) = pv[i]; }
         __syncthreads();
+        if (it + stride < it1) prefetch(it + stride);
         f32x4 acc[2][4];
 #pragma unroll
         for (int d = 0; d < 2; ++d)
 #pragma unroll
             for (int nb = 0; nb < 4; ++nb) acc[d][nb] = (f32x4){0.f, 0.f, 0.f, 0.f};
 #pragma unroll
-        for (int s = 0; s < 4; ++s) {
-            const bf16x8 a = tr2(VI + (32 * s + 8 * g + q) * 288 + (16 * w + 4 * p) * 2, 4 * 288);
+        for (int s2 = 0; s2 < 4; ++s2) {
+            const bf16x8 vb = tr2(VI + (32 * s2 + 8 * g + q) * 288 + (16 * w + 4 * p) * 2, 4 * 288);
 #pragma unroll
             for (int nb = 0; nb < 4; ++nb) {
-                const bf16x8 bfw = tr2(KFI + (32 * s + 8 * g + q) * 160 + (16 * nb + 4 * p) * 2, 4 * 160);
-                const bf16x8 bbw = tr2(KBI + (32 * s + 8 * g + q) * 160 + (16 * nb + 4 * p) * 2, 4 * 160);
-                acc[0][nb] = __builtin_amdgcn_mfma_f32_16x16x32_bf16(a, bfw, acc[0][nb], 0, 0, 0);
-                acc[1][nb] = __builtin_amdgcn_mfma_f32_16x16x32_bf16(a, bbw, acc[1][nb], 0, 0, 0);
+                const bf16x8 kf = tr2(KFI + (32 * s2 + 8 * g + q) * 160 + (16 * nb + 4 * p) * 2, 4 * 160);
+                const bf16x8 kb = tr2(KBI + (32 * s2 + 8 * g + q) * 160 + (16 * nb + 4 * p) * 2, 4 * 160);
+                acc[0][nb] = __builtin_amdgcn_mfma_f32_16x16x32_bf16(kf, vb, acc[0][nb], 0, 0, 0);
+                acc[1][nb] = __builtin_amdgcn_mfma_f32_16x16x32_bf16(kb, vb, acc[1][nb], 0, 0, 0);
             }
         }
-#pragma unroll
-        for (int nb = 0; nb < 4; ++nb)
-#pragma unroll
-            for (int r = 0; r < 4; ++r) { const int o = (16 * w + 4 * g + r) * 64 + 16 * nb + (lane & 15);
-                of[o] = f2bf(acc[0][nb][r]); ob[o] = f2bf(acc[1][nb][r]); }
+        bf16_t* of = F.KV + ((size_t)(0 * 32 + bh) * 32 + c) * 8192; bf16_t* ob = F.KV + ((size_t)(1 * 32 + bh) * 32 + c) * 8192;
+#pragma unroll
+        for (int nb = 0; nb < 4; ++nb) { const int o = (16 * w + (lane & 15)) * 64 + 16 * nb + 4 * g;
+            u32x2 a, b; a.x = cvt_pk_bf16(acc[0][nb].x, acc[0][nb].y); a.y = cvt_pk_bf16(acc[0][nb].z, acc[0][nb].w); b.x = cvt_pk_bf16(acc[1][nb].x, acc[1][nb].y); b.y = cvt_pk_bf16(acc[1][nb].z, acc[1][nb].w);
+            *(u32x2*)(of + o) = a; *(u32x2*)(ob + o) = b; }
         __syncthreads();
     }
 }
-DI void p3_ua(const Ctx& F) {
-    const Tid T = opaque_tid();
-    const size_t NT = (size_t)gridDim.x * 512, gt = (size_t)blockIdx.x * 512 + T.tid;
+DI void p4_ctx_state(const Ctx& F, int bh) {
+    const Tid T = opaque_tid();
+    LAS unsigned char* KFI = F.lds; LAS unsigned char* KBI = F.lds + 20480; LAS unsigned char* VI = F.lds + 40960;
+    const int tid = T.tid, lane = T.lane, w = T.wave, g = lane >> 4, q = (lane & 15) >> 2, p = lane & 3;
+    const int row = tid >> 2, seg = tid & 3;
+    const float l2f = log2_gamma(F.decay_logit, 0, bh & 7), l2b = log2_gamma(F.decay_logit, 1, bh & 7);
+    f32x4 acc[2][4];
+#pragma unroll
+    for (int d = 0; d < 2; ++d)
+#pragma unroll
+        for (int nb = 0; nb < 4; ++nb) acc[d][nb] = (f32x4){0.f, 0.f, 0.f, 0.f};
+    for (int cc = 0; cc < 2; ++cc) {
+        const size_t tok0 = (size_t)(bh >> 3) * CTXL + cc * CHK; const int m = cc * CHK + row;
+        const bf16_t* kp = F.KC + tok0 * 512 + (bh & 7) * 64; const bf16_t* vp = F.VC + tok0 * 1024 + (bh & 7) * 128;
+        const u32x4 k0 = *(const u32x4*)(kp + (size_t)row * 512 + seg * 16), k1 = *(const u32x4*)(kp + (size_t)row * 512 + seg * 16 + 8);
+        const float df = __builtin_amdgcn_exp2f(l2f * (float)(255 - m)), db = __builtin_amdgcn_exp2f(l2b * (float)m);
+        *(LAS u32x4*)(KFI + row * 160 + seg * 32) = scale8(k0, df); *(LAS u32x4*)(KFI + row * 160 + seg * 32 + 16) = scale8(k1, df);
+        *(LAS u32x4*)(KBI + row * 160 + seg * 32) = scale8(k0, db); *(LAS u32x4*)(KBI + row * 160 + seg * 32 + 16) = scale8(k1, db);
+#pragma unroll
+        for (int i = 0; i < 4; ++i) *(LAS u32x4*)(VI + row * 288 + seg * 64 + 16 * i) = *(const u32x4*)(vp + (size_t)row * 1024 + seg * 32 + 8 * i);
+        __syncthreads();
+#pragma unroll
+        for (int s2 = 0; s2 < 4; ++s2) {
+            const bf16x8 vb = tr2(VI + (32 * s2 + 8 * g + q) * 288 + (16 * w + 4 * p) * 2, 4 * 288);
+#pragma unroll
+            for (int nb = 0; nb < 4; ++nb) {
+                const bf16x8 kf = tr2(KFI + (32 * s2 + 8 * g + q) * 160 + (16 * nb + 4 * p) * 2, 4 * 160);
+                const bf16x8 kb = tr2(KBI + (32 * s2 + 8 * g + q) * 160 + (16 * nb + 4 * p) * 2, 4 * 160);
+                acc[0][nb] = __builtin_amdgcn_mfma_f32_16x16x32_bf16(kf, vb, acc[0][nb], 0, 0, 0);
+                acc[1][nb] = __builtin_amdgcn_mfma_f32_16x16x32_bf16(kb, vb, acc[1][nb], 0, 0, 0);
+            }
+        }
+        __syncthreads();
+    }
+    float* of = F.S0 + (size_t)(0 * 32 + bh) * 8192; float* ob = F.S0 + (size_t)(1 * 32 + bh) * 8192;
+#pragma unroll
+    for (int nb = 0; nb < 4; ++nb) { const int o = (16 * w + (lane & 15)) * 64 + 16 * nb + 4 * g; *(f32x4*)(of + o) = acc[0][nb]; *(f32x4*)(ob + o) = acc[1][nb]; }
+}
+DI void p3_ua(const Ctx& F, int blk, int nblk) {
+    const Tid T = opaque_tid();
+    const size_t NT = (size_t)nblk * 512, gt = (size_t)blk * 512 + T.tid;
     for (size_t idx = gt; idx < (size_t)MTOK * 128; idx += NT) {
         const int t = (int)(idx >> 7), c8 = (int)(idx & 127) * 8, pos = t & 4095;
         const bf16_t* hp = F.HC + (size_t)t * 1024 + c8;
@@ -528,12 +564,9 @@
     for (size_t idx = gt; idx < (size_t)2 * 32 * 4096; idx += NT) {
         const int e2 = (int)(idx & 4095), bh = (int)(idx >> 12) & 31, dir = (int)(idx >> 17);
         const float g = exp2f(log2_gamma(F.decay_logit, dir, bh & 7) * 128.f);
-        const unsigned* kvc = (const unsigned*)(F.KVC + ((size_t)(dir * 32 + bh) * 2) * 8192) + e2;
         const unsigned* kv = (const unsigned*)(F.KV + ((size_t)(dir * 32 + bh) * 32) * 8192) + e2;
         unsigned* st = (unsigned*)(F.ST + ((size_t)(dir * 32 + bh) * 32) * 8192) + e2;
-        const unsigned c0 = kvc[0], c1 = kvc[4096];
-        float s0, s1;
-        if (dir == 0) { s0 = g * bflo(c0) + bflo(c1); s1 = g * bfhi(c0) + bfhi(c1); } else { s0 = bflo(c0) + g * bflo(c1); s1 = bfhi(c0) + g * bfhi(c1); }
+        float s0 = 0.f, s1 = 0.f;
 #pragma unroll 8
         for (int i = 0; i < 32; ++i) { const int c = dir == 0 ? i : 31 - i;
             const unsigned v = kv[(size_t)c * 4096];
@@ -569,82 +602,101 @@
         const float mu = wave_sum(a + b) * (1.f / 128.f); const float da = a - mu, db = b - mu;
         const float var = wave_sum(da * da + db * db) * (1.f / 128.f); const float rstd = 1.0f / sqrtf(var + EPS);
         const float ra = da * rstd * F.gn_w[h * 128 + 2 * T.lane], rb = db * rstd * F.gn_w[h * 128 + 2 * T.lane + 1];
-        *(unsigned*)(F.UB + o) = cvt_pk_bf16(bf2f(F.SZB[o]) * ra, bf2f(F.SZB[o + 1]) * rb);
+        *(unsigned*)(F.UB + o) = cvt_pk_bf16(siluf(bf2f(F.SZB[o])) * ra, siluf(bf2f(F.SZB[o + 1])) * rb);
     }
 }
 DI void p5_ret(const Ctx& F) {
     const Tid T = opaque_tid();
     LAS unsigned char* KI = F.lds; LAS unsigned char* VI = F.lds + 20480; LAS unsigned char* SF = F.lds + 57344; LAS unsigned char* SB = F.lds + 75776;
+    LAS unsigned char* S0F = F.lds + 94208; LAS unsigned char* S0B = F.lds + 110592;
     const int tid = T.tid, lane = T.lane, w = T.wave, g = lane >> 4, q = (lane & 15) >> 2, p = lane & 3, l15 = lane & 15;
-    for (int it = blockIdx.x; it < 1024; it += gridDim.x) {
-        const int bh = it >> 5, c = it & 31, h = bh & 7; const size_t tok0 = (size_t)(bh >> 3) * SEQ + c * CHK;
-        const bf16_t* kp = F.K + tok0 * 512 + h * 64; const bf16_t* vp = F.V + tok0 * 1024 + h * 128; const bf16_t* qp = F.Q + tok0 * 512 + h * 64;
-        const bf16_t* stf = F.ST + ((size_t)(0 * 32 + bh) * 32 + c) * 8192; const bf16_t* stb = F.ST + ((size_t)(1 * 32 + bh) * 32 + c) * 8192;
+    const int row = tid >> 2, seg = tid & 3, il = 16 * w + l15;
+    for (int base = blockIdx.x * 4; base < 1024; base += gridDim.x * 4) {
+        const int bh = base >> 5, h = bh & 7;
         const float l2f = log2_gamma(F.decay_logit, 0, h), l2b = log2_gamma(F.decay_logit, 1, h);
-        { const int row = tid >> 2, seg = tid & 3;
-#pragma unroll
-            for (int i = 0; i < 2; ++i) *(LAS u32x4*)(KI + row * 160 + seg * 32 + 16 * i) = *(const u32x4*)(kp + (size_t)row * 512 + seg * 16 + 8 * i);
-#pragma unroll
-            for (int i = 0; i < 4; ++i) *(LAS u32x4*)(VI + row * 288 + seg * 64 + 16 * i) = *(const u32x4*)(vp + (size_t)row * 1024 + seg * 32 + 8 * i);
-#pragma unroll
-            for (int i = 0; i < 2; ++i) { *(LAS u32x4*)(SF + row * 144 + seg * 32 + 16 * i) = *(const u32x4*)(stf + row * 64 + seg * 16 + 8 * i);
-                *(LAS u32x4*)(SB + row * 144 + seg * 32 + 16 * i) = *(const u32x4*)(stb + row * 64 + seg * 16 + 8 * i); }
-        }
-        const int il = 16 * w + l15;
-        bf16x8 qf[2];
-#pragma unroll
-        for (int ks = 0; ks < 2; ++ks) qf[ks] = *(const bf16x8*)(qp + (size_t)il * 512 + 32 * ks + 8 * g);
-        __syncthreads();
-        f32x4 accS[8];
-#pragma unroll
-        for (int jb = 0; jb < 8; ++jb) { accS[jb] = (f32x4){0.f, 0.f, 0.f, 0.f};
-#pragma unroll
-            for (int ks = 0; ks < 2; ++ks) { const bf16x8 kf = *(const LAS bf16x8*)(KI + (16 * jb + l15) * 160 + (32 * ks + 8 * g) * 2);
-                accS[jb] = __builtin_amdgcn_mfma_f32_16x16x32_bf16(kf, qf[ks], accS[jb], 0, 0, 0); } }
-        bf16x8 pf[4];
-#pragma unroll
-        for (int s = 0; s < 4; ++s) { float pv[8];
-#pragma unroll
-            for (int e = 0; e < 8; ++e) { const int jb = 2 * s + (e >> 2), r = e & 3, j = 16 * jb + 4 * g + r, df = il - j;
-                float mk = 0.f; if (df >= 0) mk += exp2f(l2f * (float)df); if (df <= 0) mk += exp2f(l2b * (float)(-df));
-                pv[e] = accS[jb][r] * mk; }
-            u32x4 pw; pw.x = cvt_pk_bf16(pv[0], pv[1]); pw.y = cvt_pk_bf16(pv[2], pv[3]); pw.z = cvt_pk_bf16(pv[4], pv[5]); pw.w = cvt_pk_bf16(pv[6], pv[7]);
-            pf[s] = __builtin_bit_cast(bf16x8, pw); }
-        const float decf = exp2f(l2f * (float)(il + 1)), decb = exp2f(l2b * (float)(128 - il));
-        f32x4 accO[8];
-#pragma unroll
-        for (int vb = 0; vb < 8; ++vb) { f32x4 o = (f32x4){0.f, 0.f, 0.f, 0.f};
-#pragma unroll
-            for (int s = 0; s < 4; ++s) { const bf16x8 vf = tr2(VI + (32 * s + 4 * g + q) * 288 + (16 * vb + 4 * p) * 2, 16 * 288);
-                o = __builtin_amdgcn_mfma_f32_16x16x32_bf16(vf, pf[s], o, 0, 0, 0); }
-            f32x4 tf = (f32x4){0.f, 0.f, 0.f, 0.f}, tb = (f32x4){0.f, 0.f, 0.f, 0.f};
-#pragma unroll
-            for (int ks = 0; ks < 2; ++ks) { const bf16x8 sf = *(const LAS bf16x8*)(SF + (16 * vb + l15) * 144 + (32 * ks + 8 * g) * 2);
-                const bf16x8 sb = *(const LAS bf16x8*)(SB + (16 * vb + l15) * 144 + (32 * ks + 8 * g) * 2);
-                tf = __builtin_amdgcn_mfma_f32_16x16x32_bf16(sf, qf[ks], tf, 0, 0, 0); tb = __builtin_amdgcn_mfma_f32_16x16x32_bf16(sb, qf[ks], tb, 0, 0, 0); }
-            accO[vb] = o + tf * decf + tb * decb; __builtin_amdgcn_sched_barrier(0); }
-        float sm = 0.f;
-#pragma unroll
-        for (int vb = 0; vb < 8; ++vb) sm += (accO[vb].x + accO[vb].y) + (accO[vb].z + accO[vb].w);
-        sm += __shfl_xor(sm, 16); sm += __shfl_xor(sm, 32);
-        const float mu = sm * (1.f / 128.f); float sq = 0.f;
-#pragma unroll
-        for (int vb = 0; vb < 8; ++vb) { accO[vb] = accO[vb] - mu; sq += (accO[vb].x * accO[vb].x + accO[vb].y * accO[vb].y) + (accO[vb].z * accO[vb].z + accO[vb].w * accO[vb].w); }
-        sq += __shfl_xor(sq, 16); sq += __shfl_xor(sq, 32);
-        const float rstd = 1.0f / sqrtf(sq * (1.f / 128.f) + EPS);
-        __syncthreads();
-#pragma unroll
-        for (int vb = 0; vb < 8; ++vb) { const f32x4 gw = *(const f32x4*)(F.gn_w + h * 128 + 16 * vb + 4 * g); const f32x4 o = accO[vb] * rstd * gw;
-            u32x2 ow; ow.x = cvt_pk_bf16(o.x, o.y); ow.y = cvt_pk_bf16(o.z, o.w);
-            *(LAS u32x2*)(VI + il * 288 + (16 * vb + 4 * g) * 2) = ow; }
-        __syncthreads();
-        { const int row = tid >> 2, seg = tid & 3; const size_t go = (tok0 + row) * 1024 + h * 128 + seg * 32;
-#pragma unroll
-            for (int i = 0; i < 4; ++i) { const u32x4 o = *(const LAS u32x4*)(VI + row * 288 + seg * 64 + 16 * i); const u32x4 z = *(const u32x4*)(F.SZB + go + 8 * i);
-                u32x4 r; r.x = cvt_pk_bf16(bflo(o.x) * bflo(z.x), bfhi(o.x) * bfhi(z.x)); r.y = cvt_pk_bf16(bflo(o.y) * bflo(z.y), bfhi(o.y) * bfhi(z.y));
-                r.z = cvt_pk_bf16(bflo(o.z) * bflo(z.z), bfhi(o.z) * bfhi(z.z)); r.w = cvt_pk_bf16(bflo(o.w) * bflo(z.w), bfhi(o.w) * bfhi(z.w));
-                *(u32x4*)(F.UB + go + 8 * i) = r; } }
-        __syncthreads();
+        { const float* s0f = F.S0 + (size_t)(0 * 32 + bh) * 8192 + row * 64 + seg * 16; const float* s0b = F.S0 + (size_t)(1 * 32 + bh) * 8192 + row * 64 + seg * 16;
+#pragma unroll
+            for (int i = 0; i < 2; ++i) { const f32x4 a0 = *(const f32x4*)(s0f + 8 * i), a1 = *(const f32x4*)(s0f + 8 * i + 4), b0 = *(const f32x4*)(s0b + 8 * i), b1 = *(const f32x4*)(s0b + 8 * i + 4);
+                u32x4 x, y; x.x = cvt_pk_bf16(a0.x, a0.y); x.y = cvt_pk_bf16(a0.z, a0.w); x.z = cvt_pk_bf16(a1.x, a1.y); x.w = cvt_pk_bf16(a1.z, a1.w);
+                y.x = cvt_pk_bf16(b0.x, b0.y); y.y = cvt_pk_bf16(b0.z, b0.w); y.z = cvt_pk_bf16(b1.x, b1.y); y.w = cvt_pk_bf16(b1.z, b1.w);
+                *(LAS u32x4*)(S0F + row * 128 + seg * 32 + 16 * i) = x; *(LAS u32x4*)(S0B + row * 128 + seg * 32 + 16 * i) = y; } }
+        u32x4 pk[2], pv[4], pf0[2], pb0[2]; bf16x8 pq[2];
+        auto prefetch = [&](int it) { const int c = it & 31; const size_t tok0 = (size_t)(bh >> 3) * SEQ + c * CHK;
+            const bf16_t* kp = F.K + tok0 * 512 + h * 64; const bf16_t* vp = F.V + tok0 * 1024 + h * 128; const bf16_t* qp = F.Q + tok0 * 512 + h * 64;
+            const bf16_t* stf = F.ST + ((size_t)(0 * 32 + bh) * 32 + c) * 8192; const bf16_t* stb = F.ST + ((size_t)(1 * 32 + bh) * 32 + c) * 8192;
+#pragma unroll
+            for (int i = 0; i < 2; ++i) { pk[i] = *(const u32x4*)(kp + (size_t)row * 512 + seg * 16 + 8 * i); pf0[i] = *(const u32x4*)(stf + row * 64 + seg * 16 + 8 * i); pb0[i] = *(const u32x4*)(stb + row * 64 + seg * 16 + 8 * i);
+                pq[i] = *(const bf16x8*)(qp + (size_t)il * 512 + 32 * i + 8 * g); }
+#pragma unroll
+            for (int i = 0; i < 4; ++i) pv[i] = *(const u32x4*)(vp + (size_t)row * 1024 + seg * 32 + 8 * i); };
+        prefetch(base);
+        for (int k = 0; k < 4; ++k) {
+            const int it = base + k, c = it & 31; const size_t tok0 = (size_t)(bh >> 3) * SEQ + c * CHK;
+            { const float cf = __builtin_amdgcn_exp2f(l2f * 128.f * (float)c), cb = __builtin_amdgcn_exp2f(l2b * 128.f * (float)(31 - c));
+#pragma unroll
+                for (int i = 0; i < 2; ++i) { *(LAS u32x4*)(KI + row * 160 + seg * 32 + 16 * i) = pk[i];
+                    const u32x4 x = *(const LAS u32x4*)(S0F + row * 128 + seg * 32 + 16 * i), y = *(const LAS u32x4*)(S0B + row * 128 + seg * 32 + 16 * i);
+                    u32x4 of, ob;
+#pragma unroll
+                    for (int e = 0; e < 4; ++e) { of[e] = cvt_pk_bf16(bflo(pf0[i][e]) + cf * bflo(x[e]), bfhi(pf0[i][e]) + cf * bfhi(x[e])); ob[e] = cvt_pk_bf16(bflo(pb0[i][e]) + cb * bflo(y[e]), bfhi(pb0[i][e]) + cb * bfhi(y[e])); }
+                    *(LAS u32x4*)(SF + row * 144 + seg * 32 + 16 * i) = of; *(LAS u32x4*)(SB + row * 144 + seg * 32 + 16 * i) = ob; }
+#pragma unroll
+                for (int i = 0; i < 4; ++i) *(LAS u32x4*)(VI + row * 288 + seg * 64 + 16 * i) = pv[i]; }
+            bf16x8 qf[2]; qf[0] = pq[0]; qf[1] = pq[1];
+            __syncthreads();
+            if (k < 3) prefetch(it + 1);
+            f32x4 accS[8];
+#pragma unroll
+            for (int jb = 0; jb < 8; ++jb) { accS[jb] = (f32x4){0.f, 0.f, 0.f, 0.f};
+#pragma unroll
+                for (int ks = 0; ks < 2; ++ks) { const bf16x8 kf = *(const LAS bf16x8*)(KI + (16 * jb + l15) * 160 + (32 * ks + 8 * g) * 2);
+                    accS[jb] = __builtin_amdgcn_mfma_f32_16x16x32_bf16(kf, qf[ks], accS[jb], 0, 0, 0); } }
+            bf16x8 pf[4];
+#pragma unroll
+            for (int s2 = 0; s2 < 4; ++s2) { float pe[8];
+#pragma unroll
+                for (int e = 0; e < 8; ++e) { const int jb = 2 * s2 + (e >> 2), r = e & 3, j = 16 * jb + 4 * g + r, df = il - j;
+                    float mk = __builtin_amdgcn_exp2f((df >= 0 ? l2f : -l2b) * (float)df); if (df == 0) mk = 2.f;
+                    pe[e] = accS[jb][r] * mk; }
+                u32x4 pw; pw.x = cvt_pk_bf16(pe[0], pe[1]); pw.y = cvt_pk_bf16(pe[2], pe[3]); pw.z = cvt_pk_bf16(pe[4], pe[5]); pw.w = cvt_pk_bf16(pe[6], pe[7]);
+                pf[s2] = __builtin_bit_cast(bf16x8, pw); }
+            const float decf = __builtin_amdgcn_exp2f(l2f * (float)(il + 1)), decb = __builtin_amdgcn_exp2f(l2b * (float)(128 - il));
+            f32x4 accO[8];
+#pragma unroll
+            for (int vb = 0; vb < 8; ++vb) { f32x4 o = (f32x4){0.f, 0.f, 0.f, 0.f};
+#pragma unroll
+                for (int s2 = 0; s2 < 4; ++s2) { const bf16x8 vf = tr2(VI + (32 * s2 + 4 * g + q) * 288 + (16 * vb + 4 * p) * 2, 16 * 288);
+                    o = __builtin_amdgcn_mfma_f32_16x16x32_bf16(vf, pf[s2], o, 0, 0, 0); }
+                f32x4 tf = (f32x4){0.f, 0.f, 0.f, 0.f}, tb = (f32x4){0.f, 0.f, 0.f, 0.f};
+#pragma unroll
+                for (int ks = 0; ks < 2; ++ks) { const bf16x8 sf = *(const LAS bf16x8*)(SF + (16 * vb + l15) * 144 + (32 * ks + 8 * g) * 2);
+                    const bf16x8 sb = *(const LAS bf16x8*)(SB + (16 * vb + l15) * 144 + (32 * ks + 8 * g) * 2);
+                    tf = __builtin_amdgcn_mfma_f32_16x16x32_bf16(sf, qf[ks], tf, 0, 0, 0); tb = __builtin_amdgcn_mfma_f32_16x16x32_bf16(sb, qf[ks], tb, 0, 0, 0); }
+                accO[vb] = o + tf * decf + tb * decb; __builtin_amdgcn_sched_barrier(0); }
+            float sm = 0.f;
+#pragma unroll
+            for (int vb = 0; vb < 8; ++vb) sm += (accO[vb].x + accO[vb].y) + (accO[vb].z + accO[vb].w);
+            sm += __shfl_xor(sm, 16); sm += __shfl_xor(sm, 32);
+            const float mu = sm * (1.f / 128.f); float sq = 0.f;
+#pragma unroll
+            for (int vb = 0; vb < 8; ++vb) { accO[vb] = accO[vb] - mu; sq += (accO[vb].x * accO[vb].x + accO[vb].y * accO[vb].y) + (accO[vb].z * accO[vb].z + accO[vb].w * accO[vb].w); }
+            sq += __shfl_xor(sq, 16); sq += __shfl_xor(sq, 32);
+            const float rstd = 1.0f / sqrtf(sq * (1.f / 128.f) + EPS);
+            __syncthreads();
+#pragma unroll
+            for (int vb = 0; vb < 8; ++vb) { const f32x4 gw = *(const f32x4*)(F.gn_w + h * 128 + 16 * vb + 4 * g); const f32x4 o = accO[vb] * rstd * gw;
+                u32x2 ow; ow.x = cvt_pk_bf16(o.x, o.y); ow.y = cvt_pk_bf16(o.z, o.w);
+                *(LAS u32x2*)(VI + il * 288 + (16 * vb + 4 * g) * 2) = ow; }
+            __syncthreads();
+            { const size_t go = (tok0 + row) * 1024 + h * 128 + seg * 32;
+#pragma unroll
+                for (int i = 0; i < 4; ++i) { const u32x4 o = *(const LAS u32x4*)(VI + row * 288 + seg * 64 + 16 * i); const u32x4 z = *(const u32x4*)(F.SZB + go + 8 * i);
+                    u32x4 r;
+#pragma unroll
+                    for (int e = 0; e < 4; ++e) r[e] = cvt_pk_bf16(bflo(o[e]) * siluf(bflo(z[e])), bfhi(o[e]) * siluf(bfhi(z[e])));
+                    *(u32x4*)(F.UB + go + 8 * i) = r; } }
+            __syncthreads();
+        }
     }
 }
 struct SchedSq { int G, c; DI bool next(int i, pg8::Unit& u) const { const int L = i * G + c; if (L >= 256) return false; pg8::tile_of(L, 64, 4, u); return true; } };
@@ -806,7 +858,7 @@
     F.P = (bf16_t*)(ws + WS_P); F.Q = (bf16_t*)(ws + WS_Q); F.K = (bf16_t*)(ws + WS_K); F.V = (bf16_t*)(ws + WS_V); F.SZB = (bf16_t*)(ws + WS_SZB);
     F.KC = (bf16_t*)(ws + WS_KC); F.VC = (bf16_t*)(ws + WS_VC); F.UB = (bf16_t*)(ws + WS_UB);
     F.R = (bf16_t*)args.out; F.SGB = (bf16_t*)args.out + (size_t)MTOK * DM;
-    F.RET = (float*)(ws + WS_RET);
+    F.RET = (float*)(ws + WS_RET); F.S0 = (float*)(ws + WS_KVC);
     const int lo = args.ph_lo, hi = args.ph_hi; const unsigned naive = args.naive;
 #define IN(k) (lo <= (k) && (k) < hi && ((MK_PHASES >> (k)) & 1))
 #define NAIVE(k) (((naive & MK_NAIVE_AVAIL) >> (k)) & 1u)
@@ -820,8 +872,15 @@
             Sched1 S{(int)gridDim.x, (int)blockIdx.x}; Epi1 E{F.ws, F.R, F.SGB, F.ROPE};
             pg8::gemm_phase<1, Epi1, Sched1>(F.lds, Ab, Bb, S, E); }
     } SEAM(2);
-    if (IN(3)) { REP(3) { if (!NAIVE(3)) p3_kv(F); } p3_ua(F); } SEAM(3);
-    if (IN(4)) REP(4) { if (NAIVE(4)) n4_recurrence(F); else p4_scan(F); } SEAM(4);
+    if (IN(3)) {
+        if (!NAIVE(3)) {
+            const char* const Ab[2] = {(const char*)F.XM, (const char*)F.XM}; const char* const Bb[2] = {(const char*)F.WIN, (const char*)F.WIN};
+            SchedCtx S{(int)blockIdx.x}; Epi1 E{F.ws, F.R, F.SGB, F.ROPE};
+            pg8::gemm_phase<1, Epi1, SchedCtx>(F.lds, Ab, Bb, S, E);
+            if (blockIdx.x >= 24) { REP(3) p3_kv(F, blockIdx.x - 24, 1024, gridDim.x - 24); p3_ua(F, blockIdx.x - 24, gridDim.x - 24); }
+        } else p3_ua(F, blockIdx.x, gridDim.x);
+    } SEAM(3);
+    if (IN(4)) REP(4) { if (NAIVE(4)) n4_recurrence(F); else { if (blockIdx.x >= gridDim.x - 32) p4_ctx_state(F, blockIdx.x - (gridDim.x - 32)); p4_scan(F); } } SEAM(4);
     if (IN(5)) REP(5) { if (NAIVE(5)) n5_groupnorm(F); else p5_ret(F); } SEAM(5);
     if (IN(6)) REP(6) {
         if (NAIVE(6)) n6_ab(F);
```

Result: faster. 619.7 us (-3.9%).
